# Kernel tuning notes

Hardware: AMD Instinct MI355X
Metric: run time of the kernel (lower is better)

Reference implementation:

```python
"""One inference step (prompt group + sample group) of a 4-layer hybrid decoder trunk.

Each layer: adaLN-modulated RMSNorm -> single combined input projection whose columns are split among
four parallel token mixers (Mamba-2 SSD, short gated conv, sliding-window GQA with sinks + ALiBi,
chunked gMLP spatial gating) plus four per-channel sigmoid merge gates -> per-branch projections to
D_MODEL -> gated sum -> one output projection -> gated residual; then adaLN-modulated RMSNorm ->
gated ConvFFN (causal depthwise width-3 conv between up-projection and SiLU gate) -> gated residual.
Final RMSNorm.

Inputs: x_prompt (BATCH, SEQ, D_MODEL), x_sample (DEC_BATCH, DEC_SEQ, D_MODEL),
c_prompt (BATCH, D_MODEL), c_sample (DEC_BATCH, D_MODEL), per-layer sample-group state:
  state_ssm      (DEPTH, DEC_BATCH, SSD_HEADS, SSD_HEAD_DIM, SSD_STATE)
  state_ssd_conv (DEPTH, DEC_BATCH, SSD_CONV-1, SSD_CONV_DIM)
  state_sc_conv  (DEPTH, DEC_BATCH, SC_CONV-1, SC_WIDTH)
  cache_k/cache_v (DEPTH, DEC_BATCH, min(WINDOW, PAST_LEN), ATTN_KV_HEADS, ATTN_HEAD_DIM)
  state_ffn_conv (DEPTH, DEC_BATCH, FFN_CONV-1, 2*D_FF)
then the weights.

Returns (y_prompt, y_sample,
  p_ssm (DEPTH,BATCH,H,P,N), p_ssd_conv (DEPTH,BATCH,3,SSD_CONV_DIM), p_sc_conv (DEPTH,BATCH,2,SC_WIDTH),
  p_k, p_v (DEPTH,BATCH,WINDOW,KVH,HD), p_ffn_conv (DEPTH,BATCH,2,2*D_FF),
  s_ssm, s_ssd_conv, s_sc_conv, s_k, s_v, s_ffn_conv (same layouts with DEC_BATCH),
  s_gm_v (DEPTH, DEC_BATCH, DEC_SEQ, GM_WIDTH): normalised gMLP v rows of the new chunk).
"""
import math
import jax
import jax.numpy as jnp
from jax import lax

D_MODEL = 1024
BATCH = 4
SEQ = 4096
DEPTH = 4
DEC_BATCH = 128
DEC_SEQ = 4
PAST_LEN = 8192

BRANCH_WIDTH = D_MODEL
N_BRANCH = 4
SSD_D_INNER = BRANCH_WIDTH
SSD_HEAD_DIM = 64
SSD_HEADS = SSD_D_INNER // SSD_HEAD_DIM
SSD_GROUPS = 4
SSD_STATE = 64
SSD_CONV = 4
SSD_CHUNK = 128
SSD_CONV_DIM = SSD_D_INNER + 2 * SSD_GROUPS * SSD_STATE
SC_WIDTH = BRANCH_WIDTH
SC_CONV = 3
ATTN_HEAD_DIM = 64
ATTN_HEADS = BRANCH_WIDTH // ATTN_HEAD_DIM
ATTN_KV_HEADS = 4
ATTN_GROUP = ATTN_HEADS // ATTN_KV_HEADS
WINDOW = 128
GM_WIDTH = BRANCH_WIDTH
GM_GROUPS = 8
GM_CHUNK = 128
D_FF = 2816
FFN_CONV = 3
EPS = 1e-6

IN_SIZES = (SSD_D_INNER, SSD_CONV_DIM, SSD_HEADS, 3 * SC_WIDTH, ATTN_HEADS * ATTN_HEAD_DIM,
            ATTN_KV_HEADS * ATTN_HEAD_DIM, ATTN_KV_HEADS * ATTN_HEAD_DIM, 2 * GM_WIDTH, N_BRANCH * D_MODEL)
IN_OFFSETS = tuple(sum(IN_SIZES[:i + 1]) for i in range(len(IN_SIZES) - 1))
D_IN = sum(IN_SIZES)


def rmsnorm(x, g):
    xf = x.astype(jnp.float32)
    xf = xf * lax.rsqrt(jnp.mean(xf * xf, axis=-1, keepdims=True) + EPS)
    return (xf * g.astype(jnp.float32)).astype(x.dtype)


def layernorm(x, g, b):
    xf = x.astype(jnp.float32)
    xc = xf - jnp.mean(xf, axis=-1, keepdims=True)
    xf = xc * lax.rsqrt(jnp.mean(xc * xc, axis=-1, keepdims=True) + EPS)
    return (xf * g.astype(jnp.float32) + b.astype(jnp.float32)).astype(x.dtype)


def causal_dwconv(x, w, prev, b=None):
    K = w.shape[0]
    L = x.shape[1]
    xp = jnp.concatenate([prev.astype(x.dtype), x], axis=1)
    y = xp[:, 0:L] * w[0]
    for j in range(1, K):
        y = y + xp[:, j:j + L] * w[j]
    if b is not None:
        y = y + b
    return y, xp[:, L:]


def ssd_scan(xdt, dtA, Bm, Cm, s0):
    '''Exact per-token SSD recurrence h_t = exp(dtA_t) h_{t-1} + B_t (dt_t x_t), y_t = C_t h_t,
    evaluated in chunks. xdt (b,l,h,p), dtA (b,l,h), Bm/Cm (b,l,g,n), s0 (b,h,p,n).'''
    f32 = jnp.float32
    b, l, h, p = xdt.shape
    g, n = Bm.shape[2], Bm.shape[3]
    r = h // g
    T = min(SSD_CHUNK, l)
    c = l // T
    X = xdt.astype(f32).reshape(b, c, T, g, r, p)
    Bc = Bm.astype(f32).reshape(b, c, T, g, n)
    Cc = Cm.astype(f32).reshape(b, c, T, g, n)
    A_cs = jnp.cumsum(dtA.astype(f32).reshape(b, c, T, g, r), axis=2)
    diff = A_cs[:, :, :, None] - A_cs[:, :, None, :]
    causal = jnp.tril(jnp.ones((T, T), dtype=bool))[None, None, :, :, None, None]
    Lmat = jnp.exp(jnp.where(causal, diff, -jnp.inf))
    CB = jnp.einsum('bctgn,bcsgn->bctsg', Cc, Bc)
    y_diag = jnp.einsum('bctsgr,bcsgrp->bctgrp', CB[..., None] * Lmat, X)
    decay_s = jnp.exp(A_cs[:, :, -1:] - A_cs)
    states = jnp.einsum('bcsgn,bcsgr,bcsgrp->bcgrpn', Bc, decay_s, X)
    chunk_decay = jnp.exp(A_cs[:, :, -1])

    def step(S, inp):
        st, dec = inp
        return S * dec[..., None, None] + st, S

    S0 = s0.astype(f32).reshape(b, g, r, p, n)
    S_fin, S_in = lax.scan(step, S0, (jnp.moveaxis(states, 1, 0), jnp.moveaxis(chunk_decay, 1, 0)))
    S_in = jnp.moveaxis(S_in, 0, 1)
    y_off = jnp.einsum('bctgn,bcgrpn,bctgr->bctgrp', Cc, S_in, jnp.exp(A_cs))
    y = (y_diag + y_off).reshape(b, l, h, p)
    return y, S_fin.reshape(b, h, p, n)


def ssd_mixer(z, xbc, dtr, conv_prev, ssm_prev, conv_w, conv_b, dt_bias, a_log, d_skip, norm_g):
    f32 = jnp.float32
    b, l = xbc.shape[:2]
    xbc, conv_new = causal_dwconv(xbc, conv_w, conv_prev, conv_b)
    xbc = jax.nn.silu(xbc)
    xs, Bm, Cm = jnp.split(xbc, [SSD_D_INNER, SSD_D_INNER + SSD_GROUPS * SSD_STATE], axis=-1)
    xh = xs.reshape(b, l, SSD_HEADS, SSD_HEAD_DIM).astype(f32)
    Bm = Bm.reshape(b, l, SSD_GROUPS, SSD_STATE)
    Cm = Cm.reshape(b, l, SSD_GROUPS, SSD_STATE)
    dt = jax.nn.softplus(dtr.astype(f32) + dt_bias.astype(f32))
    A = -jnp.exp(a_log.astype(f32))
    y, s_new = ssd_scan(xh * dt[..., None], dt * A, Bm, Cm, ssm_prev)
    y = y + xh * d_skip.astype(f32)[:, None]
    y = y.reshape(b, l, SSD_D_INNER) * jax.nn.silu(z.astype(f32))
    yg = y.reshape(b, l, SSD_GROUPS, SSD_D_INNER // SSD_GROUPS)
    yg = yg * lax.rsqrt(jnp.mean(yg * yg, axis=-1, keepdims=True) + EPS)
    y = yg.reshape(b, l, SSD_D_INNER) * norm_g.astype(f32)
    return y.astype(z.dtype), conv_new, s_new.astype(ssm_prev.dtype)


def shortconv_mixer(bcx, conv_prev, conv_w):
    Bg, Cg, xs = jnp.split(bcx, 3, axis=-1)
    y, conv_new = causal_dwconv(Cg * xs, conv_w, conv_prev)
    return Bg * y, conv_new


def alibi_slopes():
    return 2.0 ** (-8.0 * jnp.arange(1, ATTN_HEADS + 1, dtype=jnp.float32) / ATTN_HEADS)


def attn_core(q, k, v, dist, valid, sinks):
    f32 = jnp.float32
    slopes = alibi_slopes().reshape(ATTN_KV_HEADS, ATTN_GROUP)[:, :, None, None]
    s = jnp.einsum('bnqhgd,bnkhd->bnhgqk', q.astype(f32), k.astype(f32)) * (ATTN_HEAD_DIM ** -0.5)
    s = s - slopes * dist[:, None, None]
    s = jnp.where(valid[:, None, None], s, -jnp.inf)
    sink = sinks.astype(f32).reshape(ATTN_KV_HEADS, ATTN_GROUP)[:, :, None, None]
    m = jnp.maximum(jnp.max(s, axis=-1, keepdims=True), sink)
    pr = jnp.exp(s - m)
    pr = pr / (jnp.sum(pr, axis=-1, keepdims=True) + jnp.exp(sink - m))
    return jnp.einsum('bnhgqk,bnkhd->bnqhgd', pr, v.astype(f32))


def swa_prompt(q, k, v, sinks):
    b, l = q.shape[:2]
    nb = l // WINDOW
    qb = q.reshape(b, nb, WINDOW, ATTN_KV_HEADS, ATTN_GROUP, ATTN_HEAD_DIM)
    kb = k.reshape(b, nb, WINDOW, ATTN_KV_HEADS, ATTN_HEAD_DIM)
    vb = v.reshape(b, nb, WINDOW, ATTN_KV_HEADS, ATTN_HEAD_DIM)
    pad = ((0, 0), (1, 0), (0, 0), (0, 0), (0, 0))
    kk = jnp.concatenate([jnp.pad(kb, pad)[:, :-1], kb], axis=2)
    vv = jnp.concatenate([jnp.pad(vb, pad)[:, :-1], vb], axis=2)
    qpos = jnp.arange(WINDOW)
    kpos = jnp.arange(2 * WINDOW) - WINDOW
    dist = qpos[:, None] - kpos[None, :]
    band = (dist >= 0) & (dist <= WINDOW)
    blk = jnp.arange(nb)
    valid = band[None] & ((blk[:, None, None] > 0) | (kpos[None, None, :] >= 0))
    o = attn_core(qb, kk, vv, dist[None].astype(jnp.float32), valid, sinks)
    nbuf = min(WINDOW, l)
    return o.reshape(b, l, ATTN_HEADS * ATTN_HEAD_DIM).astype(q.dtype), k[:, l - nbuf:], v[:, l - nbuf:]


def swa_sample(q, k, v, k_buf, v_buf, sinks):
    b, l = q.shape[:2]
    nbuf = k_buf.shape[1]
    kk = jnp.concatenate([k_buf.astype(k.dtype), k], axis=1)
    vv = jnp.concatenate([v_buf.astype(v.dtype), v], axis=1)
    dist = (nbuf + jnp.arange(l))[:, None] - jnp.arange(nbuf + l)[None, :]
    valid = (dist >= 0) & (dist <= WINDOW)
    o = attn_core(q[:, None], kk[:, None], vv[:, None], dist[None].astype(jnp.float32), valid[None], sinks)
    return o.reshape(b, l, ATTN_HEADS * ATTN_HEAD_DIM).astype(q.dtype), kk[:, l:], vv[:, l:]


def gmlp_mixer(uv, ln_g, ln_b, w_s, b_s):
    uv = jax.nn.gelu(uv)
    u, v = jnp.split(uv, 2, axis=-1)
    v = layernorm(v, ln_g, ln_b)
    b, l = v.shape[:2]
    T = min(GM_CHUNK, l)
    c = l // T
    vg = v.reshape(b, c, T, GM_GROUPS, GM_WIDTH // GM_GROUPS)
    W = jnp.tril(w_s[:, :T, :T])
    mixed = jnp.einsum('gts,bcsgf->bctgf', W, vg) + b_s[:, :T].T[None, None, :, :, None]
    return u * mixed.reshape(b, l, GM_WIDTH).astype(u.dtype), v


def conv_ffn(h, conv_prev, w_up, conv_w, conv_b, w_down):
    up, conv_new = causal_dwconv(h @ w_up, conv_w, conv_prev, conv_b)
    a, g = jnp.split(up, 2, axis=-1)
    return (jax.nn.silu(a) * g) @ w_down, conv_new


def run_group(x, c, is_prompt, ssm_st, ssd_conv_st, sc_conv_st, k_st, v_st, ffn_conv_st,
              w_ada, b_ada, g_norm_mix, w_in, ssd_conv_w, ssd_conv_b, ssd_dt_bias, ssd_a_log, ssd_d,
              ssd_norm_g, sc_conv_w, attn_sinks, gm_ln_g, gm_ln_b, gm_w_s, gm_b_s, w_branch, w_o,
              g_norm_ffn, ffn_w_up, ffn_conv_w, ffn_conv_b, ffn_w_down, g_final):
    b, l = x.shape[:2]
    dtp = x.dtype
    new = [[] for _ in range(6 if is_prompt else 7)]
    for i in range(DEPTH):
        mod = (jax.nn.silu(c) @ w_ada[i] + b_ada[i])[:, None, :]
        sh1, sc1, ga1, sh2, sc2, ga2 = jnp.split(mod, 6, axis=-1)
        h = rmsnorm(x, g_norm_mix[i]) * (1 + sc1) + sh1
        z, xbc, dtr, bcx, q, k, v, uv, gates = jnp.split(h @ w_in[i], IN_OFFSETS, axis=-1)
        if is_prompt:
            ssm0 = jnp.zeros((b, SSD_HEADS, SSD_HEAD_DIM, SSD_STATE), dtp)
            ssdc0 = jnp.zeros((b, SSD_CONV - 1, SSD_CONV_DIM), dtp)
            scc0 = jnp.zeros((b, SC_CONV - 1, SC_WIDTH), dtp)
            ffc0 = jnp.zeros((b, FFN_CONV - 1, 2 * D_FF), dtp)
        else:
            ssm0, ssdc0, scc0, ffc0 = ssm_st[i], ssd_conv_st[i], sc_conv_st[i], ffn_conv_st[i]
        ya, ssdc1, ssm1 = ssd_mixer(z, xbc, dtr, ssdc0, ssm0, ssd_conv_w[i], ssd_conv_b[i],
                                    ssd_dt_bias[i], ssd_a_log[i], ssd_d[i], ssd_norm_g[i])
        yb, scc1 = shortconv_mixer(bcx, scc0, sc_conv_w[i])
        q = q.reshape(b, l, ATTN_KV_HEADS, ATTN_GROUP, ATTN_HEAD_DIM)
        k = k.reshape(b, l, ATTN_KV_HEADS, ATTN_HEAD_DIM)
        v = v.reshape(b, l, ATTN_KV_HEADS, ATTN_HEAD_DIM)
        if is_prompt:
            yc, k1, v1 = swa_prompt(q, k, v, attn_sinks[i])
        else:
            yc, k1, v1 = swa_sample(q, k, v, k_st[i], v_st[i], attn_sinks[i])
        yd, v_rows = gmlp_mixer(uv, gm_ln_g[i], gm_ln_b[i], gm_w_s[i], gm_b_s[i])
        branches = jnp.stack([ya, yb.astype(dtp), yc, yd], axis=2)
        proj = jnp.einsum('blif,ifd->blid', branches, w_branch[i])
        gate = jax.nn.sigmoid(gates.astype(jnp.float32)).reshape(b, l, N_BRANCH, D_MODEL)
        merged = jnp.sum(gate * proj, axis=2).astype(dtp)
        x = x + ga1 * (merged @ w_o[i])
        h2 = rmsnorm(x, g_norm_ffn[i]) * (1 + sc2) + sh2
        yf, ffc1 = conv_ffn(h2, ffc0, ffn_w_up[i], ffn_conv_w[i], ffn_conv_b[i], ffn_w_down[i])
        x = x + ga2 * yf
        vals = (ssm1, ssdc1, scc1, k1, v1, ffc1) if is_prompt else (ssm1, ssdc1, scc1, k1, v1, ffc1, v_rows)
        for lst, val in zip(new, vals):
            lst.append(val)
    return rmsnorm(x, g_final), tuple(jnp.stack(lst, axis=0) for lst in new)


def setup_inputs(seed: int = 0) -> dict:
    key = jax.random.key(seed)
    keys = iter(jax.random.split(key, 64))

    def nrm(shape, scale):
        return scale * jax.random.normal(next(keys), shape, jnp.float32)

    n_buf = min(WINDOW, PAST_LEN)
    dt0 = jnp.exp(jax.random.uniform(next(keys), (DEPTH, SSD_HEADS), jnp.float32,
                                     math.log(1e-3), math.log(1e-1)))
    a0 = jax.random.uniform(next(keys), (DEPTH, SSD_HEADS), jnp.float32, 1.0, 16.0)
    return {
        'x_prompt': nrm((BATCH, SEQ, D_MODEL), 1.0),
        'x_sample': nrm((DEC_BATCH, DEC_SEQ, D_MODEL), 1.0),
        'c_prompt': nrm((BATCH, D_MODEL), 1.0),
        'c_sample': nrm((DEC_BATCH, D_MODEL), 1.0),
        'state_ssm': nrm((DEPTH, DEC_BATCH, SSD_HEADS, SSD_HEAD_DIM, SSD_STATE), 0.1),
        'state_ssd_conv': nrm((DEPTH, DEC_BATCH, SSD_CONV - 1, SSD_CONV_DIM), 1.0),
        'state_sc_conv': nrm((DEPTH, DEC_BATCH, SC_CONV - 1, SC_WIDTH), 1.0),
        'cache_k': nrm((DEPTH, DEC_BATCH, n_buf, ATTN_KV_HEADS, ATTN_HEAD_DIM), 1.0),
        'cache_v': nrm((DEPTH, DEC_BATCH, n_buf, ATTN_KV_HEADS, ATTN_HEAD_DIM), 1.0),
        'state_ffn_conv': nrm((DEPTH, DEC_BATCH, FFN_CONV - 1, 2 * D_FF), 1.0),
        'w_ada': nrm((DEPTH, D_MODEL, 6 * D_MODEL), 0.5 * D_MODEL ** -0.5),
        'b_ada': nrm((DEPTH, 6 * D_MODEL), 0.02),
        'g_norm_mix': 1.0 + nrm((DEPTH, D_MODEL), 0.02),
        'w_in': nrm((DEPTH, D_MODEL, D_IN), D_MODEL ** -0.5),
        'ssd_conv_w': nrm((DEPTH, SSD_CONV, SSD_CONV_DIM), SSD_CONV ** -0.5),
        'ssd_conv_b': nrm((DEPTH, SSD_CONV_DIM), 0.02),
        'ssd_dt_bias': dt0 + jnp.log(-jnp.expm1(-dt0)),
        'ssd_a_log': jnp.log(a0),
        'ssd_d': 1.0 + nrm((DEPTH, SSD_HEADS), 0.1),
        'ssd_norm_g': 1.0 + nrm((DEPTH, SSD_D_INNER), 0.02),
        'sc_conv_w': nrm((DEPTH, SC_CONV, SC_WIDTH), SC_CONV ** -0.5),
        'attn_sinks': nrm((DEPTH, ATTN_HEADS), 0.5),
        'gm_ln_g': 1.0 + nrm((DEPTH, GM_WIDTH), 0.02),
        'gm_ln_b': nrm((DEPTH, GM_WIDTH), 0.02),
        'gm_w_s': nrm((DEPTH, GM_GROUPS, GM_CHUNK, GM_CHUNK), GM_CHUNK ** -0.5),
        'gm_b_s': 1.0 + nrm((DEPTH, GM_GROUPS, GM_CHUNK), 0.1),
        'w_branch': nrm((DEPTH, N_BRANCH, BRANCH_WIDTH, D_MODEL), BRANCH_WIDTH ** -0.5),
        'w_o': nrm((DEPTH, D_MODEL, D_MODEL), D_MODEL ** -0.5),
        'g_norm_ffn': 1.0 + nrm((DEPTH, D_MODEL), 0.02),
        'ffn_w_up': nrm((DEPTH, D_MODEL, 2 * D_FF), D_MODEL ** -0.5),
        'ffn_conv_w': nrm((DEPTH, FFN_CONV, 2 * D_FF), FFN_CONV ** -0.5),
        'ffn_conv_b': nrm((DEPTH, 2 * D_FF), 0.02),
        'ffn_w_down': nrm((DEPTH, D_FF, D_MODEL), D_FF ** -0.5),
        'g_final': 1.0 + nrm((D_MODEL,), 0.02),
    }


def reference(x_prompt, x_sample, c_prompt, c_sample, state_ssm, state_ssd_conv, state_sc_conv,
              cache_k, cache_v, state_ffn_conv, w_ada, b_ada, g_norm_mix, w_in, ssd_conv_w, ssd_conv_b,
              ssd_dt_bias, ssd_a_log, ssd_d, ssd_norm_g, sc_conv_w, attn_sinks, gm_ln_g, gm_ln_b,
              gm_w_s, gm_b_s, w_branch, w_o, g_norm_ffn, ffn_w_up, ffn_conv_w, ffn_conv_b, ffn_w_down,
              g_final):
    weights = (w_ada, b_ada, g_norm_mix, w_in, ssd_conv_w, ssd_conv_b, ssd_dt_bias, ssd_a_log, ssd_d,
               ssd_norm_g, sc_conv_w, attn_sinks, gm_ln_g, gm_ln_b, gm_w_s, gm_b_s, w_branch, w_o,
               g_norm_ffn, ffn_w_up, ffn_conv_w, ffn_conv_b, ffn_w_down, g_final)
    y_prompt, (p_ssm, p_ssd_conv, p_sc_conv, p_k, p_v, p_ffn_conv) = run_group(
        x_prompt, c_prompt, True, None, None, None, None, None, None, *weights)
    y_sample, (s_ssm, s_ssd_conv, s_sc_conv, s_k, s_v, s_ffn_conv, s_gm_v) = run_group(
        x_sample, c_sample, False, state_ssm, state_ssd_conv, state_sc_conv, cache_k, cache_v,
        state_ffn_conv, *weights)
    return (y_prompt, y_sample, p_ssm, p_ssd_conv, p_sc_conv, p_k, p_v, p_ffn_conv,
            s_ssm, s_ssd_conv, s_sc_conv, s_k, s_v, s_ffn_conv, s_gm_v)
```

## Files before the change

### kernel.hip

```cpp
#include <hip/hip_runtime.h>
#include <hip/hip_cooperative_groups.h>
#include <cstdio>
namespace cg = cooperative_groups;

typedef unsigned short bf16_t;
typedef short bf16x8 __attribute__((ext_vector_type(8)));
typedef float f32x4 __attribute__((ext_vector_type(4)));
typedef unsigned u32x4 __attribute__((ext_vector_type(4)));
typedef unsigned u32x2 __attribute__((ext_vector_type(2)));
#define LAS __attribute__((address_space(3)))

constexpr int NTOK = 16896, NPR = 16384;
constexpr int LDP = 13568;
constexpr int C_Z = 0, C_XBC = 1024, C_DTR = 2560, C_BCX = 2576, C_Q = 5648, C_K = 6672, C_V = 6928, C_UV = 7184, C_GATE = 9232, C_END = 13328;
constexpr int NCOND = 132;
constexpr float EPSF = 1e-6f;

constexpr size_t WS_WIN = 0;
constexpr size_t WS_WBR = WS_WIN + (size_t)4 * 13568 * 1024 * 2;
constexpr size_t WS_WO = WS_WBR + (size_t)16 * 1024 * 1024 * 2;
constexpr size_t WS_WUP = WS_WO + (size_t)4 * 1024 * 1024 * 2;
constexpr size_t WS_WDN = WS_WUP + (size_t)4 * 5632 * 1024 * 2;
constexpr size_t WS_WADA = WS_WDN + (size_t)4 * 1024 * 2816 * 2;
constexpr size_t WS_CACT = WS_WADA + (size_t)4 * 6144 * 1024 * 2;
constexpr size_t WS_MOD = WS_CACT + (size_t)256 * 1024 * 2;
constexpr size_t WS_H = WS_MOD + (size_t)4 * NCOND * 6144 * 4;
constexpr size_t WS_MSUM = WS_H + (size_t)NTOK * 1024 * 2;
constexpr size_t WS_PROJ = WS_MSUM + (size_t)NTOK * 1024 * 4;
constexpr size_t WS_END = WS_PROJ + (size_t)NTOK * LDP * 2;
constexpr size_t WS_BAR = WS_END;
constexpr size_t WS_SSDST = WS_WADA;
constexpr size_t WS_SSDDEC = WS_WADA + (size_t)4 * 32 * 16 * 4096 * 4;
constexpr size_t UP_BYTES = (size_t)NTOK * 5632 * 2;

constexpr size_t O_YP = 0, O_YS = 16777216, O_PSSM = O_YS + 524288, O_PSSDC = O_PSSM + 1048576, O_PSCC = O_PSSDC + 73728,
                 O_PK = O_PSCC + 32768, O_PV = O_PK + 524288, O_PFFC = O_PV + 524288, O_SSSM = O_PFFC + 180224,
                 O_SSSDC = O_SSSM + 33554432, O_SSCC = O_SSSDC + 2359296, O_SK = O_SSCC + 1048576, O_SV = O_SK + 16777216,
                 O_SFFC = O_SV + 16777216, O_SGMV = O_SFFC + 5767168, O_END = O_SGMV + 2097152;

struct Params { const float* in[34]; float* out; unsigned char* ws; int ph_lo, ph_hi; };

constexpr int LDS_BYTES = 155648;

__device__ __forceinline__ float bf2f(bf16_t v) { return __uint_as_float((unsigned)v << 16); }
__device__ __forceinline__ float bflo(unsigned v) { return __uint_as_float(v << 16); }
__device__ __forceinline__ float bfhi(unsigned v) { return __uint_as_float(v & 0xffff0000u); }
__device__ __forceinline__ unsigned pk2(float lo, float hi) { unsigned r; asm("v_cvt_pk_bf16_f32 %0, %1, %2" : "=v"(r) : "v"(lo), "v"(hi)); return r; }
__device__ __forceinline__ bf16_t f2bf(float f) { return (bf16_t)(pk2(f, 0.f) & 0xffffu); }
__device__ __forceinline__ float wave_sum(float v) {
#pragma unroll
    for (int o = 32; o > 0; o >>= 1) v += __shfl_xor(v, o);
    return v;
}
__device__ __forceinline__ int otid() { int t = threadIdx.x; asm volatile("" : "+v"(t)); return t; }
__device__ __forceinline__ float sigmoidf_(float x) { return 1.f / (1.f + __expf(-x)); }
__device__ __forceinline__ float siluf_(float x) { return x / (1.f + __expf(-x)); }
__device__ __forceinline__ float geluf_(float x) { const float u = 0.7978845608f * (x + 0.044715f * x * x * x); return x / (1.f + __expf(-2.f * u)); }
__device__ __forceinline__ float softplusf_(float x) { return fmaxf(x, 0.f) + log1pf(__expf(-fabsf(x))); }
__device__ __forceinline__ float silu_fast(float x) { return x * __builtin_amdgcn_rcpf(1.f + __expf(-x)); }
__device__ __forceinline__ float sigmoid_fast(float x) { return __builtin_amdgcn_rcpf(1.f + __expf(-x)); }
__device__ __forceinline__ float gelu_fast(float x) { const float u = 0.7978845608f * (x + 0.044715f * x * x * x); return x * __builtin_amdgcn_rcpf(1.f + __expf(-2.f * u)); }
__device__ __forceinline__ int cond_row(int r) { return r < NPR ? (r >> 12) : 4 + ((r - NPR) >> 2); }
__device__ __forceinline__ int seq_start(int r) { return r < NPR ? (r & ~4095) : NPR + ((r - NPR) & ~3); }

constexpr int BM = 256, BK = 64, HALF = 128, HTB = HALF * BK * 2;
__device__ __forceinline__ int lds_byte(int r, int c) { const int st = (r >> 4) * 2 + (c >> 5), rr = r & 15, cc = c & 31, ob = rr * 64 + cc * 2; return st * 1024 + (ob ^ (((ob >> 9) & 1) << 5)); }
__device__ __forceinline__ void stage_rc(int b, int& R, int& C) { const int st = b / 1024, sb = b % 1024, swz = sb ^ (((sb >> 9) & 1) << 5); R = (st >> 1) * 16 + swz / 64; C = (st & 1) * 32 + (swz % 64) / 2; }
__device__ __forceinline__ int perm32(int rho) { const int n = rho >> 4, i = rho & 15; return 8 * (i >> 2) + 4 * n + (i & 3); }

struct Unit { int pm, pn, z; };
struct Gemm { const bf16_t* A; const bf16_t* Bt; int lda, ldb, K, nM, nN; int ao0, ao1, ao2, ao3; size_t zB; };
__device__ __forceinline__ int gemm_aofs(const Gemm& g, int z) { return z == 0 ? g.ao0 : (z == 1 ? g.ao1 : (z == 2 ? g.ao2 : g.ao3)); }

template <int ZN> __device__ __forceinline__ bool unit_next(const Gemm& g, int i, Unit& u) {
    const int tile = i / ZN; u.z = i - tile * ZN;
    const long L = (long)tile * gridDim.x + blockIdx.x; const int nwg = g.nM * g.nN; if (L >= nwg) return false;
    int wgid = (int)L; { const int q = nwg / 8, r = nwg % 8, xcd = wgid % 8, off = wgid / 8; wgid = (xcd < r ? xcd * (q + 1) : r * (q + 1) + (xcd - r) * q) + off; }
    const int nig = 8 * g.nN, gid = wgid / nig, fm = gid * 8, gsz = (g.nM - fm) < 8 ? (g.nM - fm) : 8;
    u.pm = fm + ((wgid % nig) % gsz); u.pn = (wgid % nig) / gsz; return true;
}

template <class Epi, int ZN>
__device__ __forceinline__ void gemm_phase(LAS unsigned char* lds, const Gemm g, const Epi& E) {
    const int tid = otid(), wid = __builtin_amdgcn_readfirstlane(tid >> 6), lane = tid & 63, wr = wid >> 2, wc = wid & 3, fr = lane & 15, fq = lane >> 4;
    const int K = g.K, nt = K / BK;
    unsigned voffA[2], voffB[2];
#pragma unroll
    for (int i = 0; i < 2; ++i) { int R, C; stage_rc(tid * 16 + i * 8192, R, C); const int Rb = Epi::PERM ? ((R & ~31) + perm32(R & 31)) : R;
        voffA[i] = (unsigned)(R * g.lda + C) * 2u; voffB[i] = (unsigned)(Rb * g.ldb + C) * 2u; }
    const size_t kstep = (size_t)(BK * 2);
    const size_t hstepA = (size_t)HALF * g.lda * 2, hstepB = (size_t)HALF * g.ldb * 2;
    const size_t tstepA = 2 * hstepA, tstepB = 2 * hstepB;
    const unsigned ldsw = (unsigned)wid * 1024u;
    const int aoff = lds_byte(wr * 64 + fr, fq * 8), boff = lds_byte(wc * 32 + fr, fq * 8);
#define PG8_SA(b, h) (((b) * 2 + (h)) * HTB)
#define PG8_SB(b, h) ((4 + (b) * 2 + (h)) * HTB)
#define PG8_STAGE(bufoff, gbase, voff) do { _Pragma("unroll") for (int _i = 0; _i < 2; ++_i) \
        __builtin_amdgcn_global_load_lds((const unsigned*)((const char*)(gbase) + (voff)[_i]), (LAS unsigned*)(lds + (bufoff) + ldsw + _i * 8192), 16, 0, 0); } while (0)
#define PG8_LDA(dst, b, h) do { _Pragma("unroll") for (int m = 0; m < 4; ++m) _Pragma("unroll") for (int k = 0; k < 2; ++k) dst[m][k] = *(const LAS bf16x8*)(lds + PG8_SA(b, h) + aoff + m * 2048 + k * 1024); } while (0)
#define PG8_LDB(dst, b, h) do { _Pragma("unroll") for (int n = 0; n < 2; ++n) _Pragma("unroll") for (int k = 0; k < 2; ++k) dst[n][k] = *(const LAS bf16x8*)(lds + PG8_SB(b, h) + boff + n * 2048 + k * 1024); } while (0)
#define PG8_MMA(ai, bj, At, Bt) do { __builtin_amdgcn_s_setprio(1); _Pragma("unroll") for (int m = 0; m < 4; ++m) _Pragma("unroll") for (int n = 0; n < 2; ++n) _Pragma("unroll") for (int k = 0; k < 2; ++k) \
        acc[ai][bj][m][n] = __builtin_amdgcn_mfma_f32_16x16x32_bf16(Bt[n][k], At[m][k], acc[ai][bj][m][n], 0, 0, 0); __builtin_amdgcn_s_setprio(0); } while (0)
#define PG8_WAIT_V(n) asm volatile("s_waitcnt vmcnt(" #n ")" ::: "memory")
#define PG8_WAIT_L(n) asm volatile("s_waitcnt lgkmcnt(" #n ")" ::: "memory")
#define PG8_BAR __builtin_amdgcn_s_barrier()
#define PG8_SCHED __builtin_amdgcn_sched_barrier(0)
    Unit cur, nxt; int ui = 0;
    if (!unit_next<ZN>(g, 0, cur)) return;
    f32x4 acc[2][2][4][2];
#pragma unroll
    for (int a = 0; a < 2; ++a)
#pragma unroll
        for (int b = 0; b < 2; ++b)
#pragma unroll
            for (int m = 0; m < 4; ++m)
#pragma unroll
                for (int n = 0; n < 2; ++n) acc[a][b][m][n] = (f32x4){0.f, 0.f, 0.f, 0.f};
    bf16x8 At[4][2], B0[2][2], B1[2][2];
    const char* cA = (const char*)g.A + (size_t)cur.pm * tstepA + (size_t)gemm_aofs(g, cur.z) * 2;
    const char* cB = (const char*)g.Bt + (size_t)cur.pn * tstepB + (size_t)cur.z * g.zB * 2;
    PG8_WAIT_V(0);
    PG8_STAGE(PG8_SB(0, 0), cB, voffB); PG8_STAGE(PG8_SA(0, 0), cA, voffA); PG8_STAGE(PG8_SB(0, 1), cB + hstepB, voffB); PG8_STAGE(PG8_SA(0, 1), cA + hstepA, voffA);
    if (wr == 1) PG8_BAR;
    PG8_WAIT_V(4); PG8_BAR;
    PG8_STAGE(PG8_SB(1, 0), cB + kstep, voffB); PG8_STAGE(PG8_SA(1, 0), cA + kstep, voffA); PG8_STAGE(PG8_SB(1, 1), cB + hstepB + kstep, voffB);
    PG8_WAIT_V(6); PG8_BAR;
    for (;;) {
        const bool has_next = unit_next<ZN>(g, ui + 1, nxt);
        const char* nA = has_next ? (const char*)g.A + (size_t)nxt.pm * tstepA + (size_t)gemm_aofs(g, nxt.z) * 2 : cA;
        const char* nB = has_next ? (const char*)g.Bt + (size_t)nxt.pn * tstepB + (size_t)nxt.z * g.zB * 2 : cB;
        for (int t = 0; t < nt; t += 2) {
            const bool last = (t == nt - 2);
            const char* a1 = cA + (size_t)(t + 1) * kstep;
            const char* a2 = last ? nA : cA + (size_t)(t + 2) * kstep; const char* b2 = last ? nB : cB + (size_t)(t + 2) * kstep;
            const char* a3 = a2 + kstep; const char* b3 = b2 + kstep;
            PG8_LDB(B0, 0, 0); PG8_SCHED; PG8_LDA(At, 0, 0); PG8_STAGE(PG8_SA(1, 1), a1 + hstepA, voffA);
            PG8_WAIT_L(8); PG8_BAR; PG8_WAIT_L(0); PG8_MMA(0, 0, At, B0); PG8_BAR; PG8_SCHED;
            PG8_LDB(B1, 0, 1); PG8_STAGE(PG8_SB(0, 0), b2, voffB);
            PG8_BAR; PG8_WAIT_L(0); PG8_MMA(0, 1, At, B1); PG8_BAR;
            PG8_LDA(At, 0, 1); PG8_STAGE(PG8_SA(0, 0), a2, voffA);
            PG8_BAR; PG8_WAIT_L(0); PG8_MMA(1, 0, At, B0); PG8_BAR; PG8_SCHED;
            PG8_STAGE(PG8_SB(0, 1), b2 + hstepB, voffB);
            PG8_WAIT_V(6); PG8_BAR; PG8_MMA(1, 1, At, B1); PG8_BAR;
            PG8_LDB(B0, 1, 0); PG8_SCHED; PG8_LDA(At, 1, 0); PG8_STAGE(PG8_SA(0, 1), a2 + hstepA, voffA);
            PG8_WAIT_L(8); PG8_BAR; PG8_WAIT_L(0); PG8_MMA(0, 0, At, B0); PG8_BAR; PG8_SCHED;
            PG8_LDB(B1, 1, 1); PG8_STAGE(PG8_SB(1, 0), b3, voffB);
            PG8_BAR; PG8_WAIT_L(0); PG8_MMA(0, 1, At, B1); PG8_BAR;
            PG8_LDA(At, 1, 1); PG8_STAGE(PG8_SA(1, 0), a3, voffA);
            PG8_BAR; PG8_WAIT_L(0); PG8_MMA(1, 0, At, B0); PG8_BAR; PG8_SCHED;
            PG8_STAGE(PG8_SB(1, 1), b3 + hstepB, voffB);
            PG8_WAIT_V(6); PG8_BAR; PG8_MMA(1, 1, At, B1); PG8_BAR;
        }
        E(acc, cur, wr, wc, fr, fq);
        if (!has_next) break;
#pragma unroll
        for (int a = 0; a < 2; ++a)
#pragma unroll
            for (int b = 0; b < 2; ++b)
#pragma unroll
                for (int m = 0; m < 4; ++m)
#pragma unroll
                    for (int n = 0; n < 2; ++n) acc[a][b][m][n] = (f32x4){0.f, 0.f, 0.f, 0.f};
        cur = nxt; cA = nA; cB = nB; ++ui;
    }
    PG8_WAIT_V(0);
    if (wr == 0) PG8_BAR;
    PG8_BAR;
#undef PG8_SA
#undef PG8_SB
#undef PG8_STAGE
#undef PG8_LDA
#undef PG8_LDB
#undef PG8_MMA
#undef PG8_WAIT_V
#undef PG8_WAIT_L
#undef PG8_BAR
#undef PG8_SCHED
}

struct EpiMod {
    static constexpr bool PERM = false;
    float* mod; const float* bada;
    __device__ __forceinline__ void operator()(const f32x4 (&acc)[2][2][4][2], const Unit& u, int wr, int wc, int fr, int fq) const {
#pragma unroll
        for (int ai = 0; ai < 2; ++ai)
#pragma unroll
            for (int m = 0; m < 4; ++m) { const int r = u.pm * BM + ai * HALF + wr * 64 + m * 16 + fr; if (r >= NCOND) continue;
#pragma unroll
                for (int bj = 0; bj < 2; ++bj)
#pragma unroll
                    for (int n = 0; n < 2; ++n) { const int c = u.pn * BM + bj * HALF + wc * 32 + n * 16 + fq * 4; const int layer = c / 6144, cc = c - layer * 6144;
                        const f32x4 b = *(const f32x4*)(bada + c); *(f32x4*)(mod + ((size_t)(layer * NCOND + r)) * 6144 + cc) = acc[ai][bj][m][n] + b; } }
    }
};
struct EpiProj {
    static constexpr bool PERM = true;
    bf16_t* O;
    __device__ __forceinline__ void operator()(const f32x4 (&acc)[2][2][4][2], const Unit& u, int wr, int wc, int fr, int fq) const {
#pragma unroll
        for (int bj = 0; bj < 2; ++bj) { const int c = u.pn * BM + bj * HALF + wc * 32 + fq * 8; const int mode = (c >= C_GATE) ? 2 : (c >= C_UV ? 1 : 0);
#pragma unroll
            for (int ai = 0; ai < 2; ++ai)
#pragma unroll
                for (int m = 0; m < 4; ++m) { const int r = u.pm * BM + ai * HALF + wr * 64 + m * 16 + fr;
                    float v[8];
#pragma unroll
                    for (int i = 0; i < 8; ++i) { float x = acc[ai][bj][m][i >> 2][i & 3]; v[i] = mode == 2 ? sigmoid_fast(x) : (mode == 1 ? gelu_fast(x) : x); }
                    u32x4 o; o[0] = pk2(v[0], v[1]); o[1] = pk2(v[2], v[3]); o[2] = pk2(v[4], v[5]); o[3] = pk2(v[6], v[7]);
                    *(u32x4*)(O + (size_t)r * LDP + c) = o; } }
    }
};
struct EpiUp {
    static constexpr bool PERM = true;
    bf16_t* O;
    __device__ __forceinline__ void operator()(const f32x4 (&acc)[2][2][4][2], const Unit& u, int wr, int wc, int fr, int fq) const {
#pragma unroll
        for (int bj = 0; bj < 2; ++bj) { const int c = u.pn * BM + bj * HALF + wc * 32 + fq * 8;
#pragma unroll
            for (int ai = 0; ai < 2; ++ai)
#pragma unroll
                for (int m = 0; m < 4; ++m) { const int r = u.pm * BM + ai * HALF + wr * 64 + m * 16 + fr;
                    const f32x4 a = acc[ai][bj][m][0], b = acc[ai][bj][m][1];
                    u32x4 o; o[0] = pk2(a[0], a[1]); o[1] = pk2(a[2], a[3]); o[2] = pk2(b[0], b[1]); o[3] = pk2(b[2], b[3]);
                    *(u32x4*)(O + (size_t)r * 5632 + c) = o; } }
    }
};
struct EpiBranch {
    static constexpr bool PERM = true;
    const bf16_t* proj; float* msum; bf16_t* merged;
    __device__ __forceinline__ void operator()(const f32x4 (&acc)[2][2][4][2], const Unit& u, int wr, int wc, int fr, int fq) const {
        const int z = u.z;
#pragma unroll
        for (int bj = 0; bj < 2; ++bj) { const int c = u.pn * BM + bj * HALF + wc * 32 + fq * 8;
#pragma unroll
            for (int ai = 0; ai < 2; ++ai)
#pragma unroll
                for (int m = 0; m < 4; ++m) { const int r = u.pm * BM + ai * HALF + wr * 64 + m * 16 + fr;
                    const u32x4 gv = *(const u32x4*)(proj + (size_t)r * LDP + C_GATE + z * 1024 + c);
                    float* mp = msum + (size_t)r * 1024 + c;
                    f32x4 s0 = (f32x4){0.f, 0.f, 0.f, 0.f}, s1 = s0;
                    if (z > 0) { s0 = *(const f32x4*)mp; s1 = *(const f32x4*)(mp + 4); }
                    const f32x4 a = acc[ai][bj][m][0], b = acc[ai][bj][m][1];
                    s0[0] += bflo(gv[0]) * a[0]; s0[1] += bfhi(gv[0]) * a[1]; s0[2] += bflo(gv[1]) * a[2]; s0[3] += bfhi(gv[1]) * a[3];
                    s1[0] += bflo(gv[2]) * b[0]; s1[1] += bfhi(gv[2]) * b[1]; s1[2] += bflo(gv[3]) * b[2]; s1[3] += bfhi(gv[3]) * b[3];
                    if (z < 3) { *(f32x4*)mp = s0; *(f32x4*)(mp + 4) = s1; }
                    else { u32x4 o; o[0] = pk2(s0[0], s0[1]); o[1] = pk2(s0[2], s0[3]); o[2] = pk2(s1[0], s1[1]); o[3] = pk2(s1[2], s1[3]);
                        *(u32x4*)(merged + (size_t)r * 1024 + c) = o; } } }
    }
};
struct EpiResid {
    static constexpr bool PERM = false;
    const float* xin_p; const float* xin_s; float* xout; const float* ga;
    __device__ __forceinline__ void operator()(const f32x4 (&acc)[2][2][4][2], const Unit& u, int wr, int wc, int fr, int fq) const {
#pragma unroll
        for (int ai = 0; ai < 2; ++ai)
#pragma unroll
            for (int m = 0; m < 4; ++m) { const int r = u.pm * BM + ai * HALF + wr * 64 + m * 16 + fr;
                const float* xr = r < NPR ? xin_p + (size_t)r * 1024 : xin_s + (size_t)(r - NPR) * 1024;
                const float* gr = ga + (size_t)cond_row(r) * 6144;
#pragma unroll
                for (int bj = 0; bj < 2; ++bj)
#pragma unroll
                    for (int n = 0; n < 2; ++n) { const int c = u.pn * BM + bj * HALF + wc * 32 + n * 16 + fq * 4;
                        const f32x4 xv = *(const f32x4*)(xr + c), gv = *(const f32x4*)(gr + c);
                        *(f32x4*)(xout + (size_t)r * 1024 + c) = xv + gv * acc[ai][bj][m][n]; } }
    }
};

struct CTile { const float* src; bf16_t* dst; int K, N, k0, n0; };
__device__ __forceinline__ CTile conv_decode(const Params& P, int t) {
    constexpr int T_IN = 3392, T_BR = 1024, T_O = 256, T_UP = 1408, T_DN = 704, T_ADA = 1536, T_L = T_IN + T_BR + T_O + T_UP + T_DN + T_ADA;
    const int layer = t / T_L; int r = t - layer * T_L; CTile c;
    if (r < T_IN) { c.src = P.in[13] + (size_t)layer * 1024 * 13328; c.dst = (bf16_t*)(P.ws + WS_WIN) + (size_t)layer * 13568 * 1024; c.K = 1024; c.N = 13328; c.k0 = (r / 212) * 64; c.n0 = (r % 212) * 64; return c; }
    r -= T_IN;
    if (r < T_BR) { const int br = r >> 8, q = r & 255; c.src = P.in[26] + (size_t)(layer * 4 + br) * 1048576; c.dst = (bf16_t*)(P.ws + WS_WBR) + (size_t)(layer * 4 + br) * 1048576; c.K = 1024; c.N = 1024; c.k0 = (q >> 4) * 64; c.n0 = (q & 15) * 64; return c; }
    r -= T_BR;
    if (r < T_O) { c.src = P.in[27] + (size_t)layer * 1048576; c.dst = (bf16_t*)(P.ws + WS_WO) + (size_t)layer * 1048576; c.K = 1024; c.N = 1024; c.k0 = (r >> 4) * 64; c.n0 = (r & 15) * 64; return c; }
    r -= T_O;
    if (r < T_UP) { c.src = P.in[29] + (size_t)layer * 1024 * 5632; c.dst = (bf16_t*)(P.ws + WS_WUP) + (size_t)layer * 5632 * 1024; c.K = 1024; c.N = 5632; c.k0 = (r / 88) * 64; c.n0 = (r % 88) * 64; return c; }
    r -= T_UP;
    if (r < T_DN) { c.src = P.in[32] + (size_t)layer * 2816 * 1024; c.dst = (bf16_t*)(P.ws + WS_WDN) + (size_t)layer * 1024 * 2816; c.K = 2816; c.N = 1024; c.k0 = (r >> 4) * 64; c.n0 = (r & 15) * 64; return c; }
    r -= T_DN;
    c.src = P.in[10] + (size_t)layer * 1024 * 6144; c.dst = (bf16_t*)(P.ws + WS_WADA) + (size_t)layer * 6144 * 1024; c.K = 1024; c.N = 6144; c.k0 = (r / 96) * 64; c.n0 = (r % 96) * 64; return c;
}
__device__ void phase_convert(const Params& P, float* T) {
    constexpr int NT = 4 * 8320;
    const int tid = otid();
    int t = blockIdx.x;
    CTile cur = conv_decode(P, t < NT ? t : 0);
    float v[8], nv[8];
#pragma unroll
    for (int e = 0; e < 8; ++e) { const int idx = tid + e * 512, k = idx >> 6, n = idx & 63; v[e] = (t < NT && cur.n0 + n < cur.N) ? cur.src[(size_t)(cur.k0 + k) * cur.N + cur.n0 + n] : 0.f; }
    for (; t < NT; t += gridDim.x) {
        const int tn = t + gridDim.x; const bool hn = tn < NT; const CTile nxt = conv_decode(P, hn ? tn : 0);
#pragma unroll
        for (int e = 0; e < 8; ++e) { const int idx = tid + e * 512, k = idx >> 6, n = idx & 63; nv[e] = (hn && nxt.n0 + n < nxt.N) ? nxt.src[(size_t)(nxt.k0 + k) * nxt.N + nxt.n0 + n] : 0.f; }
#pragma unroll
        for (int e = 0; e < 8; ++e) { const int idx = tid + e * 512, k = idx >> 6, n = idx & 63; T[k * 65 + n] = v[e]; }
        __syncthreads();
        { const int n = tid >> 3, kc = (tid & 7) * 8; float x[8];
#pragma unroll
          for (int j = 0; j < 8; ++j) x[j] = T[(kc + j) * 65 + n];
          u32x4 o; o[0] = pk2(x[0], x[1]); o[1] = pk2(x[2], x[3]); o[2] = pk2(x[4], x[5]); o[3] = pk2(x[6], x[7]);
          *(u32x4*)(cur.dst + (size_t)(cur.n0 + n) * cur.K + cur.k0 + kc) = o; }
        __syncthreads();
#pragma unroll
        for (int e = 0; e < 8; ++e) v[e] = nv[e];
        cur = nxt;
    }
    bf16_t* cact = (bf16_t*)(P.ws + WS_CACT);
    for (int i = blockIdx.x * 512 + otid(); i < 256 * 1024; i += gridDim.x * 512) {
        const int r = i >> 10, c = i & 1023; float v = 0.f;
        if (r < 4) v = siluf_(P.in[2][r * 1024 + c]); else if (r < NCOND) v = siluf_(P.in[3][(r - 4) * 1024 + c]);
        cact[i] = f2bf(v);
    }
}

__device__ void phase_norm(const float* xp, const float* xs, const float* g, const float* modL, int shofs, int scofs, bf16_t* hout) {
    const int tid = otid(); const int w = tid >> 6, lane = tid & 63;
    for (int r = blockIdx.x * 8 + w; r < NTOK; r += gridDim.x * 8) {
        const float* x = r < NPR ? xp + (size_t)r * 1024 : xs + (size_t)(r - NPR) * 1024;
        const float* mr = modL + (size_t)cond_row(r) * 6144;
        f32x4 v[4]; float ss = 0.f;
#pragma unroll
        for (int i = 0; i < 4; ++i) { v[i] = *(const f32x4*)(x + i * 256 + lane * 4); ss += v[i][0] * v[i][0] + v[i][1] * v[i][1] + v[i][2] * v[i][2] + v[i][3] * v[i][3]; }
        ss = wave_sum(ss); const float rs = rsqrtf(ss * (1.f / 1024.f) + EPSF);
#pragma unroll
        for (int i = 0; i < 4; ++i) { const int c = i * 256 + lane * 4;
            const f32x4 gv = *(const f32x4*)(g + c), sc = *(const f32x4*)(mr + scofs + c), sh = *(const f32x4*)(mr + shofs + c);
            f32x4 o = v[i] * rs * gv * (sc + 1.f) + sh;
            u32x2 pk; pk[0] = pk2(o[0], o[1]); pk[1] = pk2(o[2], o[3]);
            *(u32x2*)(hout + (size_t)r * 1024 + c) = pk; }
    }
}
__device__ void phase_final_norm(float* x, const float* g) {
    const int tid = otid(); const int w = tid >> 6, lane = tid & 63;
    for (int r = blockIdx.x * 8 + w; r < NTOK; r += gridDim.x * 8) {
        float* xr = x + (size_t)r * 1024; f32x4 v[4]; float ss = 0.f;
#pragma unroll
        for (int i = 0; i < 4; ++i) { v[i] = *(const f32x4*)(xr + i * 256 + lane * 4); ss += v[i][0] * v[i][0] + v[i][1] * v[i][1] + v[i][2] * v[i][2] + v[i][3] * v[i][3]; }
        ss = wave_sum(ss); const float rs = rsqrtf(ss * (1.f / 1024.f) + EPSF);
#pragma unroll
        for (int i = 0; i < 4; ++i) { const int c = i * 256 + lane * 4; const f32x4 gv = *(const f32x4*)(g + c); *(f32x4*)(xr + c) = v[i] * rs * gv; }
    }
}

template <int MODE>
__device__ void ssd_item(const Params& P, int layer, int item, float* L) {
    const int tid = otid(), w = tid >> 6, lane = tid & 63;
    bf16_t* proj = (bf16_t*)(P.ws + WS_PROJ);
    float* states = (float*)(P.ws + WS_SSDST); float* decs = (float*)(P.ws + WS_SSDDEC);
    int r0, nsteps, half, seq0, b = 0, c = 0, sb = 0;
    if (MODE == 2) { sb = item >> 1; half = item & 1; r0 = NPR + sb * 4; nsteps = 4; seq0 = r0; }
    else { b = item >> 6; c = (item >> 1) & 31; half = item & 1; r0 = b * 4096 + c * 128; nsteps = 128; seq0 = b * 4096; }
    float* XS = L; float* ZS = XS + 16 * 512; float* BS = ZS + 16 * 512; float* CS = BS + 16 * 128; float* DTS = CS + 16 * 128; float* DAS = DTS + 128; float* SSQ = DAS + 128;
    const float* cw = P.in[14] + (size_t)layer * 4 * 1536; const float* cb = P.in[15] + (size_t)layer * 1536;
    const float* prev = P.in[5] + ((size_t)(layer * 128 + sb)) * 3 * 1536;
    const int hd = half * 8 + w, gl = w >> 2;
    float h[64];
    if (MODE == 0) {
#pragma unroll
        for (int n = 0; n < 64; ++n) h[n] = 0.f;
    } else {
        const float* s0p = (MODE == 1) ? states + ((size_t)((b * 32 + c) * 16 + hd)) * 4096 + lane * 64
                                       : P.in[4] + ((size_t)((layer * 128 + sb) * 16 + hd)) * 4096 + lane * 64;
#pragma unroll
        for (int n4 = 0; n4 < 16; ++n4) { const f32x4 v = *(const f32x4*)(s0p + n4 * 4); h[n4 * 4] = v[0]; h[n4 * 4 + 1] = v[1]; h[n4 * 4 + 2] = v[2]; h[n4 * 4 + 3] = v[3]; }
    }
    const float Dh = P.in[18][layer * 16 + hd];
    float decp = 1.f;
    for (int s0 = 0; s0 < nsteps; s0 += 16) {
        const int ns = (nsteps - s0) < 16 ? (nsteps - s0) : 16;
        __syncthreads();
        for (int idx = tid; idx < ns * 768; idx += 512) {
            const int t = idx / 768, ch = idx - t * 768;
            int cx;
            if (ch < 512) cx = half * 512 + ch; else if (ch < 640) cx = 1024 + half * 128 + (ch - 512); else cx = 1280 + half * 128 + (ch - 640);
            float a = cb[cx];
#pragma unroll
            for (int k = 0; k < 4; ++k) { const int step = s0 + t - 3 + k, rr = r0 + step; float raw;
                if (rr >= seq0) raw = bf2f(proj[(size_t)rr * LDP + C_XBC + cx]);
                else raw = (MODE == 2) ? prev[(3 + step) * 1536 + cx] : 0.f;
                a += cw[k * 1536 + cx] * raw; }
            a = siluf_(a);
            if (ch < 512) { XS[t * 512 + ch] = a; if (MODE != 0) ZS[t * 512 + ch] = bf2f(proj[(size_t)(r0 + s0 + t) * LDP + C_Z + cx]); }
            else if (ch < 640) BS[t * 128 + ch - 512] = a; else CS[t * 128 + ch - 640] = a;
        }
        if (tid < ns * 8) { const int t = tid >> 3, ww = tid & 7, hh = half * 8 + ww;
            const float dt = softplusf_(bf2f(proj[(size_t)(r0 + s0 + t) * LDP + C_DTR + hh]) + P.in[16][layer * 16 + hh]);
            DTS[t * 8 + ww] = dt; DAS[t * 8 + ww] = __expf(-dt * __expf(P.in[17][layer * 16 + hh])); }
        __syncthreads();
        for (int t = 0; t < ns; ++t) {
            const float a = DAS[t * 8 + w], dt = DTS[t * 8 + w], xv = XS[t * 512 + w * 64 + lane], xd = xv * dt; decp *= a;
            const f32x4* B4 = (const f32x4*)(BS + t * 128 + gl * 64);
#pragma unroll
            for (int n4 = 0; n4 < 16; ++n4) { const f32x4 bv = B4[n4];
                h[n4 * 4] = a * h[n4 * 4] + xd * bv[0]; h[n4 * 4 + 1] = a * h[n4 * 4 + 1] + xd * bv[1]; h[n4 * 4 + 2] = a * h[n4 * 4 + 2] + xd * bv[2]; h[n4 * 4 + 3] = a * h[n4 * 4 + 3] + xd * bv[3]; }
            if (MODE != 0) {
                const f32x4* C4 = (const f32x4*)(CS + t * 128 + gl * 64); float y0 = 0.f, y1 = 0.f;
#pragma unroll
                for (int n4 = 0; n4 < 16; ++n4) { const f32x4 cv = C4[n4]; y0 += h[n4 * 4] * cv[0] + h[n4 * 4 + 2] * cv[2]; y1 += h[n4 * 4 + 1] * cv[1] + h[n4 * 4 + 3] * cv[3]; }
                float y = y0 + y1 + Dh * xv; y *= siluf_(ZS[t * 512 + w * 64 + lane]);
                const float sq = wave_sum(y * y); if (lane == 0) SSQ[(s0 + t) * 8 + w] = sq;
                proj[(size_t)(r0 + s0 + t) * LDP + C_Z + hd * 64 + lane] = f2bf(y);
            }
        }
    }
    if (MODE == 0) {
        float* sp = states + ((size_t)((b * 32 + c) * 16 + hd)) * 4096 + lane * 64;
#pragma unroll
        for (int n4 = 0; n4 < 16; ++n4) *(f32x4*)(sp + n4 * 4) = (f32x4){h[n4 * 4], h[n4 * 4 + 1], h[n4 * 4 + 2], h[n4 * 4 + 3]};
        if (lane == 0) decs[(b * 32 + c) * 16 + hd] = decp;
    }
    if (MODE == 2) {
        float* sp = P.out + O_SSSM + ((size_t)((layer * 128 + sb) * 16 + hd)) * 4096 + lane * 64;
#pragma unroll
        for (int n4 = 0; n4 < 16; ++n4) *(f32x4*)(sp + n4 * 4) = (f32x4){h[n4 * 4], h[n4 * 4 + 1], h[n4 * 4 + 2], h[n4 * 4 + 3]};
    }
    if (MODE != 0) {
        __syncthreads();
        const float ng = P.in[19][layer * 1024 + hd * 64 + lane];
        for (int t = 0; t < nsteps; ++t) {
            const float tot = SSQ[t * 8 + gl * 4] + SSQ[t * 8 + gl * 4 + 1] + SSQ[t * 8 + gl * 4 + 2] + SSQ[t * 8 + gl * 4 + 3];
            const float sc = rsqrtf(tot * (1.f / 256.f) + EPSF) * ng;
            bf16_t* ap = proj + (size_t)(r0 + t) * LDP + C_Z + hd * 64 + lane; *ap = f2bf(bf2f(*ap) * sc);
        }
    }
}

__device__ __forceinline__ int xt_idx(int row, int t) { return row * 136 + ((((t >> 3) ^ ((row >> 3) & 15)) << 3) | (t & 7)); }
__device__ __forceinline__ void ssd_stage_dt(const Params& P, int layer, const bf16_t* proj, size_t r0, int g, float* DT, float* ACS, int tid) {
    { const int hh = tid >> 7, t = tid & 127, hd = g * 4 + hh;
      const float dt = softplusf_(bf2f(proj[(r0 + t) * LDP + C_DTR + hd]) + P.in[16][layer * 16 + hd]);
      DT[hh * 128 + t] = dt; ACS[hh * 128 + t] = -dt * __expf(P.in[17][layer * 16 + hd]); }
    __syncthreads();
    if (tid < 256) { const int hh = tid >> 6, l = tid & 63; const float a0 = ACS[hh * 128 + 2 * l], a1 = ACS[hh * 128 + 2 * l + 1]; float sum = a0 + a1;
#pragma unroll
        for (int o = 1; o < 64; o <<= 1) { const float v = __shfl_up(sum, o); if (l >= o) sum += v; }
        ACS[hh * 128 + 2 * l] = sum - a1; ACS[hh * 128 + 2 * l + 1] = sum; }
    __syncthreads();
}
template <int PASS>
__device__ __forceinline__ void ssd_stage_conv(const Params& P, int layer, const bf16_t* proj, size_t r0, bool first, int g, const float* DT, const float* ACS, bf16_t* XT4, bf16_t* Bx, bf16_t* Cs, int tid) {
    const int slot = tid & 63, seg = tid >> 6;
    if (slot < (PASS ? 48 : 40)) {
        int cx; if (slot < 32) cx = g * 256 + slot * 8; else if (slot < 40) cx = 1024 + g * 64 + (slot - 32) * 8; else cx = 1280 + g * 64 + (slot - 40) * 8;
        const float* cw = P.in[14] + (size_t)layer * 4 * 1536 + cx; const float* cb = P.in[15] + (size_t)layer * 1536 + cx;
        float wt[4][8], bb[8], win[3][8];
#pragma unroll
        for (int k = 0; k < 4; ++k) { const f32x4 a = *(const f32x4*)(cw + k * 1536), c = *(const f32x4*)(cw + k * 1536 + 4);
#pragma unroll
            for (int i = 0; i < 4; ++i) { wt[k][i] = a[i]; wt[k][4 + i] = c[i]; } }
        { const f32x4 a = *(const f32x4*)cb, c = *(const f32x4*)(cb + 4);
#pragma unroll
          for (int i = 0; i < 4; ++i) { bb[i] = a[i]; bb[4 + i] = c[i]; } }
        const int t0 = seg * 16;
#pragma unroll
        for (int k = 0; k < 3; ++k) { u32x4 raw = (u32x4){0u, 0u, 0u, 0u};
            if (!(first && seg == 0)) raw = *(const u32x4*)(proj + (r0 + t0 - 3 + k) * LDP + C_XBC + cx);
#pragma unroll
            for (int i = 0; i < 4; ++i) { win[k][2 * i] = bflo(raw[i]); win[k][2 * i + 1] = bfhi(raw[i]); } }
        u32x4 cur4[4], nxt4[4];
#pragma unroll
        for (int q = 0; q < 4; ++q) { cur4[q] = *(const u32x4*)(proj + (r0 + t0 + q) * LDP + C_XBC + cx); nxt4[q] = cur4[q]; }
        for (int gq = 0; gq < 4; ++gq) {
            if (gq < 3) {
#pragma unroll
                for (int q = 0; q < 4; ++q) nxt4[q] = *(const u32x4*)(proj + (r0 + t0 + gq * 4 + 4 + q) * LDP + C_XBC + cx); }
#pragma unroll
            for (int q = 0; q < 4; ++q) {
                const int t = t0 + gq * 4 + q; const u32x4 raw = cur4[q];
                float cur[8], o[8];
#pragma unroll
                for (int i = 0; i < 4; ++i) { cur[2 * i] = bflo(raw[i]); cur[2 * i + 1] = bfhi(raw[i]); }
#pragma unroll
                for (int i = 0; i < 8; ++i) { o[i] = siluf_(bb[i] + wt[0][i] * win[0][i] + wt[1][i] * win[1][i] + wt[2][i] * win[2][i] + wt[3][i] * cur[i]); win[0][i] = win[1][i]; win[1][i] = win[2][i]; win[2][i] = cur[i]; }
                if (slot < 32) { const int hh = slot >> 3, p0 = (slot & 7) * 8; float sc = DT[hh * 128 + t]; if (PASS == 0) sc *= __expf(ACS[hh * 128 + 127] - ACS[hh * 128 + t]);
#pragma unroll
                    for (int i = 0; i < 8; ++i) XT4[xt_idx(hh * 64 + p0 + i, t)] = f2bf(o[i] * sc); }
                else if (slot < 40) { const int n0 = (slot - 32) * 8;
                    if (PASS == 0) {
#pragma unroll
                        for (int i = 0; i < 8; ++i) Bx[xt_idx(n0 + i, t)] = f2bf(o[i]); }
                    else { u32x4 pk; pk[0] = pk2(o[0], o[1]); pk[1] = pk2(o[2], o[3]); pk[2] = pk2(o[4], o[5]); pk[3] = pk2(o[6], o[7]); *(u32x4*)(Bx + t * 72 + n0) = pk; } }
                else { const int n0 = (slot - 40) * 8; u32x4 pk; pk[0] = pk2(o[0], o[1]); pk[1] = pk2(o[2], o[3]); pk[2] = pk2(o[4], o[5]); pk[3] = pk2(o[6], o[7]); *(u32x4*)(Cs + t * 72 + n0) = pk; }
            }
#pragma unroll
            for (int q = 0; q < 4; ++q) cur4[q] = nxt4[q];
        }
    }
}
__device__ void ssd_pass1_item(const Params& P, int layer, int item, unsigned char* lds) {
    const int tid = otid(), w = __builtin_amdgcn_readfirstlane(tid >> 6), lane = tid & 63, fr = lane & 15, fq = lane >> 4;
    const int b = item >> 7, c = (item >> 2) & 31, g = item & 3; const size_t r0 = (size_t)b * 4096 + (size_t)c * 128;
    const bf16_t* proj = (const bf16_t*)(P.ws + WS_PROJ);
    float* states = (float*)(P.ws + WS_SSDST); float* decs = (float*)(P.ws + WS_SSDDEC);
    bf16_t* XT4 = (bf16_t*)lds; bf16_t* BT = XT4 + 256 * 136; float* DT = (float*)(BT + 64 * 136); float* ACS = DT + 512;
    __syncthreads();
    ssd_stage_dt(P, layer, proj, r0, g, DT, ACS, tid);
    ssd_stage_conv<0>(P, layer, proj, r0, c == 0, g, DT, ACS, XT4, BT, nullptr, tid);
    __syncthreads();
    const int hh = w >> 1, pb = (w & 1) * 2;
    f32x4 acc[2][4];
#pragma unroll
    for (int pi = 0; pi < 2; ++pi)
#pragma unroll
        for (int nt = 0; nt < 4; ++nt) acc[pi][nt] = (f32x4){0.f, 0.f, 0.f, 0.f};
#pragma unroll
    for (int ks = 0; ks < 4; ++ks) { bf16x8 a[2];
#pragma unroll
        for (int pi = 0; pi < 2; ++pi) a[pi] = *(const bf16x8*)(XT4 + xt_idx(hh * 64 + (pb + pi) * 16 + fr, ks * 32 + fq * 8));
#pragma unroll
        for (int nt = 0; nt < 4; ++nt) { const bf16x8 bv = *(const bf16x8*)(BT + xt_idx(nt * 16 + fr, ks * 32 + fq * 8));
#pragma unroll
            for (int pi = 0; pi < 2; ++pi) acc[pi][nt] = __builtin_amdgcn_mfma_f32_16x16x32_bf16(a[pi], bv, acc[pi][nt], 0, 0, 0); } }
    float* sp = states + ((size_t)((b * 32 + c) * 16 + g * 4 + hh)) * 4096;
#pragma unroll
    for (int pi = 0; pi < 2; ++pi)
#pragma unroll
        for (int nt = 0; nt < 4; ++nt)
#pragma unroll
            for (int j = 0; j < 4; ++j) sp[((pb + pi) * 16 + fq * 4 + j) * 64 + nt * 16 + fr] = acc[pi][nt][j];
    if (tid < 4) decs[(b * 32 + c) * 16 + g * 4 + tid] = __expf(ACS[tid * 128 + 127]);
}
__device__ void ssd_pass3_item(const Params& P, int layer, int item, unsigned char* lds) {
    const int tid = otid(), w = __builtin_amdgcn_readfirstlane(tid >> 6), lane = tid & 63, fr = lane & 15, fq = lane >> 4;
    const int b = item >> 7, c = (item >> 2) & 31, g = item & 3; const size_t r0 = (size_t)b * 4096 + (size_t)c * 128;
    bf16_t* proj = (bf16_t*)(P.ws + WS_PROJ);
    const float* states = (const float*)(P.ws + WS_SSDST);
    bf16_t* Cs = (bf16_t*)lds; bf16_t* Bs = Cs + 128 * 72; bf16_t* Sin = Bs; bf16_t* XT4 = Bs + 128 * 72; bf16_t* Ms = XT4 + 256 * 136; float* DT = (float*)(Ms + 128 * 136); float* ACS = DT + 512;
    __syncthreads();
    ssd_stage_dt(P, layer, proj, r0, g, DT, ACS, tid);
    ssd_stage_conv<1>(P, layer, proj, r0, c == 0, g, DT, ACS, XT4, Bs, Cs, tid);
    __syncthreads();
    f32x4 CB[8];
#pragma unroll
    for (int st = 0; st < 8; ++st) { CB[st] = (f32x4){0.f, 0.f, 0.f, 0.f};
        if (st <= w) {
#pragma unroll
            for (int ks = 0; ks < 2; ++ks) { const bf16x8 a = *(const bf16x8*)(Cs + (16 * w + fr) * 72 + ks * 32 + fq * 8), bv = *(const bf16x8*)(Bs + (16 * st + fr) * 72 + ks * 32 + fq * 8);
                CB[st] = __builtin_amdgcn_mfma_f32_16x16x32_bf16(a, bv, CB[st], 0, 0, 0); } } }
    float ssq[4] = {0.f, 0.f, 0.f, 0.f};
    const int nks = (w >> 1) + 1;
    bf16_t* zrow[4];
#pragma unroll
    for (int j = 0; j < 4; ++j) zrow[j] = proj + (r0 + 16 * w + fq * 4 + j) * LDP + C_Z + g * 256 + fr;
    f32x4 sna, snc;
    { const float* sp = states + ((size_t)((b * 32 + c) * 16 + g * 4)) * 4096 + (tid >> 3) * 64 + (tid & 7) * 8; sna = *(const f32x4*)sp; snc = *(const f32x4*)(sp + 4); }
    for (int hh = 0; hh < 4; ++hh) {
        const int hd = g * 4 + hh;
        __syncthreads();
        { const int p = tid >> 3, n0 = (tid & 7) * 8;
          u32x4 pk; pk[0] = pk2(sna[0], sna[1]); pk[1] = pk2(sna[2], sna[3]); pk[2] = pk2(snc[0], snc[1]); pk[3] = pk2(snc[2], snc[3]);
          *(u32x4*)(Sin + p * 72 + n0) = pk;
          if (hh < 3) { const float* sp = states + ((size_t)((b * 32 + c) * 16 + hd + 1)) * 4096 + p * 64 + n0; sna = *(const f32x4*)sp; snc = *(const f32x4*)(sp + 4); } }
        float acs_t[4];
#pragma unroll
        for (int j = 0; j < 4; ++j) acs_t[j] = ACS[hh * 128 + 16 * w + fq * 4 + j];
#pragma unroll
        for (int st = 0; st < 8; ++st) { if (st <= (w | 1)) { const float acs_s = ACS[hh * 128 + 16 * st + fr];
#pragma unroll
            for (int j = 0; j < 4; ++j) { const int t = 16 * w + fq * 4 + j, sx = 16 * st + fr; const float v = (st <= w && sx <= t) ? CB[st][j] * __expf(acs_t[j] - acs_s) : 0.f; Ms[t * 136 + sx] = f2bf(v); } } }
        __syncthreads();
        bf16_t zv[4][4];
#pragma unroll
        for (int j = 0; j < 4; ++j)
#pragma unroll
            for (int pt = 0; pt < 4; ++pt) zv[j][pt] = *(zrow[j] + hh * 64 + pt * 16);
        f32x4 yd[4], yo[4];
#pragma unroll
        for (int pt = 0; pt < 4; ++pt) { yd[pt] = (f32x4){0.f, 0.f, 0.f, 0.f}; yo[pt] = (f32x4){0.f, 0.f, 0.f, 0.f}; }
        for (int ks = 0; ks < nks; ++ks) { const bf16x8 a = *(const bf16x8*)(Ms + (16 * w + fr) * 136 + ks * 32 + fq * 8);
#pragma unroll
            for (int pt = 0; pt < 4; ++pt) { const bf16x8 bv = *(const bf16x8*)(XT4 + xt_idx(hh * 64 + pt * 16 + fr, ks * 32 + fq * 8)); yd[pt] = __builtin_amdgcn_mfma_f32_16x16x32_bf16(a, bv, yd[pt], 0, 0, 0); } }
#pragma unroll
        for (int ks = 0; ks < 2; ++ks) { const bf16x8 a = *(const bf16x8*)(Cs + (16 * w + fr) * 72 + ks * 32 + fq * 8);
#pragma unroll
            for (int pt = 0; pt < 4; ++pt) { const bf16x8 bv = *(const bf16x8*)(Sin + (pt * 16 + fr) * 72 + ks * 32 + fq * 8); yo[pt] = __builtin_amdgcn_mfma_f32_16x16x32_bf16(a, bv, yo[pt], 0, 0, 0); } }
        const float Dh = P.in[18][layer * 16 + hd];
#pragma unroll
        for (int j = 0; j < 4; ++j) { const int t = 16 * w + fq * 4 + j; const float et = __expf(acs_t[j]), idt = 1.f / DT[hh * 128 + t];
#pragma unroll
            for (int pt = 0; pt < 4; ++pt) { const int p = pt * 16 + fr; const float x = bf2f(XT4[xt_idx(hh * 64 + p, t)]) * idt;
                bf16_t* zp = zrow[j] + hh * 64 + pt * 16;
                float y = yd[pt][j] + et * yo[pt][j] + Dh * x; y *= silu_fast(bf2f(zv[j][pt])); ssq[j] += y * y; *zp = f2bf(y); } }
    }
    asm volatile("s_waitcnt vmcnt(0)" ::: "memory");
    const float* ng = P.in[19] + layer * 1024 + g * 256 + fr;
#pragma unroll
    for (int j = 0; j < 4; ++j) { float v = ssq[j];
#pragma unroll
        for (int o = 8; o > 0; o >>= 1) v += __shfl_xor(v, o);
        ssq[j] = rsqrtf(v * (1.f / 256.f) + EPSF); }
    for (int hb = 0; hb < 16; hb += 4) { bf16_t yv[4][4]; float gv[4];
#pragma unroll
        for (int q = 0; q < 4; ++q) { gv[q] = ng[(hb + q) * 16];
#pragma unroll
            for (int j = 0; j < 4; ++j) yv[q][j] = *(zrow[j] + (hb + q) * 16); }
#pragma unroll
        for (int q = 0; q < 4; ++q)
#pragma unroll
            for (int j = 0; j < 4; ++j) *(zrow[j] + (hb + q) * 16) = f2bf(bf2f(yv[q][j]) * ssq[j] * gv[q]); }
}
__device__ void phase_ssd_scan(const Params& P, int layer) {
    float* states = (float*)(P.ws + WS_SSDST); const float* decs = (const float*)(P.ws + WS_SSDDEC);
    for (int e = blockIdx.x * 512 + otid(); e < 4 * 16 * 4096; e += gridDim.x * 512) {
        const int b = e >> 16, hd = (e >> 12) & 15, pn = e & 4095; float carry = 0.f;
        float st[32], dc[32];
#pragma unroll
        for (int c = 0; c < 32; ++c) { st[c] = states[((size_t)((b * 32 + c) * 16 + hd)) * 4096 + pn]; dc[c] = decs[(b * 32 + c) * 16 + hd]; }
#pragma unroll
        for (int c = 0; c < 32; ++c) { states[((size_t)((b * 32 + c) * 16 + hd)) * 4096 + pn] = carry; carry = carry * dc[c] + st[c]; }
        P.out[O_PSSM + ((size_t)((layer * 4 + b) * 16 + hd)) * 4096 + pn] = carry;
    }
}

__device__ void attn_prompt_item(const Params& P, int layer, int item, unsigned char* lds, bool dry = false) {
    const int tid = otid(), w = tid >> 6, lane = tid & 63, fr = lane & 15, fq = lane >> 4;
    const int b = item >> 7, nb = (item >> 2) & 31, kvh = item & 3;
    bf16_t* proj = (bf16_t*)(P.ws + WS_PROJ);
    bf16_t* Ks = (bf16_t*)lds;
    bf16_t* Vt = Ks + 256 * 72;
    bf16_t* Pw = Vt + 64 * 280 + w * 16 * 168;
    const long rowK0 = (long)b * 4096 + (long)(nb - 1) * 128;
    const bf16_t* qbase = proj + ((size_t)b * 4096 + (size_t)nb * 128 + w * 16 + fr) * LDP + C_Q + kvh * 256 + fq * 8;
    bf16x8 qa[2], qn[2];
#pragma unroll
    for (int ks = 0; ks < 2; ++ks) { qa[ks] = *(const bf16x8*)(qbase + ks * 32); qn[ks] = qa[ks]; }
    __syncthreads();
#pragma unroll
    for (int idx = tid; idx < 2048; idx += 512) { const int kj = idx >> 3, seg = idx & 7; u32x4 v = (u32x4){0u, 0u, 0u, 0u};
        if (nb > 0 || kj >= 128) v = *(const u32x4*)(proj + (size_t)(rowK0 + kj) * LDP + C_K + kvh * 64 + seg * 8);
        *(u32x4*)(Ks + kj * 72 + seg * 8) = v; }
#pragma unroll
    for (int idx = tid; idx < 2048; idx += 512) { const int seg = idx >> 8, kj = idx & 255; u32x4 v = (u32x4){0u, 0u, 0u, 0u};
        if (nb > 0 || kj >= 128) v = *(const u32x4*)(proj + (size_t)(rowK0 + kj) * LDP + C_V + kvh * 64 + seg * 8);
#pragma unroll
        for (int i = 0; i < 8; ++i) Vt[(seg * 8 + i) * 280 + kj] = (bf16_t)((v[i >> 1] >> ((i & 1) * 16)) & 0xffffu); }
    for (int idx = tid; idx < 64 * 24; idx += 512) { const int d = idx / 24, cc = 256 + idx % 24; Vt[d * 280 + cc] = 0; }
    for (int i = lane; i < 384; i += 64) Pw[(i / 24) * 168 + 144 + i % 24] = 0;
    __syncthreads();
    const int q0 = w * 16;
    const size_t qrow0 = (size_t)b * 4096 + (size_t)nb * 128 + q0;
    for (int gi = 0; gi < 4; ++gi) {
        const int hq = kvh * 4 + gi;
        const float slope = exp2f(-0.5f * (float)(hq + 1));
        const float sink = P.in[21][layer * 16 + hq];
        if (gi < 3) {
#pragma unroll
            for (int ks = 0; ks < 2; ++ks) qn[ks] = *(const bf16x8*)(qbase + (gi + 1) * 64 + ks * 32); }
        f32x4 S[9];
#pragma unroll
        for (int nt = 0; nt < 9; ++nt) { f32x4 a = (f32x4){0.f, 0.f, 0.f, 0.f}; const bf16_t* kp = Ks + (q0 + nt * 16 + fr) * 72 + fq * 8;
#pragma unroll
            for (int ks = 0; ks < 2; ++ks) { const bf16x8 kb = *(const bf16x8*)(kp + ks * 32); a = __builtin_amdgcn_mfma_f32_16x16x32_bf16(qa[ks], kb, a, 0, 0, 0); }
            S[nt] = a; }
        float mx[4] = {-INFINITY, -INFINITY, -INFINITY, -INFINITY};
#pragma unroll
        for (int nt = 0; nt < 9; ++nt)
#pragma unroll
            for (int j = 0; j < 4; ++j) { const int dist = (fq * 4 + j) - (nt * 16 + fr) + 128; const bool valid = dist >= 0 && dist <= 128 && (nb > 0 || (q0 + nt * 16 + fr) >= 128);
                const float s = valid ? S[nt][j] * 0.125f - slope * (float)dist : -INFINITY; S[nt][j] = s; mx[j] = fmaxf(mx[j], s); }
        float inv[4];
#pragma unroll
        for (int j = 0; j < 4; ++j) { float m = mx[j];
#pragma unroll
            for (int o = 8; o > 0; o >>= 1) m = fmaxf(m, __shfl_xor(m, o));
            m = fmaxf(m, sink); float sum = 0.f;
#pragma unroll
            for (int nt = 0; nt < 9; ++nt) { const float p = __expf(S[nt][j] - m); S[nt][j] = p; sum += p; }
#pragma unroll
            for (int o = 8; o > 0; o >>= 1) sum += __shfl_xor(sum, o);
            inv[j] = 1.f / (sum + __expf(sink - m)); }
#pragma unroll
        for (int nt = 0; nt < 9; ++nt)
#pragma unroll
            for (int j = 0; j < 4; ++j) Pw[(fq * 4 + j) * 168 + nt * 16 + fr] = f2bf(S[nt][j]);
        asm volatile("s_waitcnt lgkmcnt(0)" ::: "memory"); __builtin_amdgcn_wave_barrier();
        f32x4 O[4];
#pragma unroll
        for (int dt = 0; dt < 4; ++dt) O[dt] = (f32x4){0.f, 0.f, 0.f, 0.f};
#pragma unroll
        for (int ks = 0; ks < 5; ++ks) { const bf16x8 pa = *(const bf16x8*)(Pw + fr * 168 + ks * 32 + fq * 8);
#pragma unroll
            for (int dt = 0; dt < 4; ++dt) { const bf16x8 vb = *(const bf16x8*)(Vt + (dt * 16 + fr) * 280 + q0 + ks * 32 + fq * 8); O[dt] = __builtin_amdgcn_mfma_f32_16x16x32_bf16(pa, vb, O[dt], 0, 0, 0); } }
        asm volatile("s_waitcnt lgkmcnt(0)" ::: "memory"); __builtin_amdgcn_wave_barrier();
#pragma unroll
        for (int dt = 0; dt < 4; ++dt)
#pragma unroll
            for (int j = 0; j < 4; ++j) { if (!dry) proj[(qrow0 + fq * 4 + j) * LDP + C_Q + hq * 64 + dt * 16 + fr] = f2bf(O[dt][j] * inv[j]); }
        qa[0] = qn[0]; qa[1] = qn[1];
    }
    if (nb == 31) {
        for (int idx = tid; idx < 128 * 64; idx += 512) { const int t = idx >> 6, d = idx & 63; const size_t row = (size_t)b * 4096 + 3968 + t;
            const size_t o = ((size_t)((layer * 4 + b) * 128 + t)) * 256 + kvh * 64 + d;
            P.out[O_PK + o] = bf2f(proj[row * LDP + C_K + kvh * 64 + d]); P.out[O_PV + o] = bf2f(proj[row * LDP + C_V + kvh * 64 + d]); }
    }
}
__device__ void attn_sample_item(const Params& P, int layer, int item, float* L, bool dry = false) {
    const int tid = otid(), w = tid >> 6, lane = tid & 63;
    const int sb = item >> 2, kvh = item & 3, r0 = NPR + sb * 4;
    bf16_t* proj = (bf16_t*)(P.ws + WS_PROJ);
    float* Kf = L; float* Vf = Kf + 132 * 65; float* Q = Vf + 132 * 65; float* Sc = Q + 16 * 64;
    const float* ck = P.in[7] + ((size_t)(layer * 128 + sb)) * 128 * 256; const float* cv = P.in[8] + ((size_t)(layer * 128 + sb)) * 128 * 256;
    __syncthreads();
    {
        f32x4 kq[4], vq[4];
#pragma unroll
        for (int i = 0; i < 4; ++i) { const int idx = tid + i * 512, j = idx >> 4, d4 = (idx & 15) * 4; kq[i] = *(const f32x4*)(ck + (size_t)j * 256 + kvh * 64 + d4); vq[i] = *(const f32x4*)(cv + (size_t)j * 256 + kvh * 64 + d4); }
#pragma unroll
        for (int i = 0; i < 4; ++i) { const int idx = tid + i * 512, j = idx >> 4, d4 = (idx & 15) * 4;
#pragma unroll
            for (int e = 0; e < 4; ++e) { Kf[j * 65 + d4 + e] = kq[i][e]; Vf[j * 65 + d4 + e] = vq[i][e]; }
            if (j >= 4) { const size_t o = ((size_t)((layer * 128 + sb) * 128 + (j - 4))) * 256 + kvh * 64 + d4; *(f32x4*)(P.out + O_SK + o) = kq[i]; *(f32x4*)(P.out + O_SV + o) = vq[i]; } }
        if (tid < 256) { const int j = 128 + (tid >> 6), d = tid & 63; const float kv = bf2f(proj[(size_t)(r0 + j - 128) * LDP + C_K + kvh * 64 + d]), vv = bf2f(proj[(size_t)(r0 + j - 128) * LDP + C_V + kvh * 64 + d]);
            Kf[j * 65 + d] = kv; Vf[j * 65 + d] = vv; const size_t o = ((size_t)((layer * 128 + sb) * 128 + (j - 4))) * 256 + kvh * 64 + d; P.out[O_SK + o] = kv; P.out[O_SV + o] = vv; }
    }
    for (int idx = tid; idx < 1024; idx += 512) { const int qr = idx >> 6, d = idx & 63; Q[idx] = bf2f(proj[(size_t)(r0 + (qr >> 2)) * LDP + C_Q + (kvh * 4 + (qr & 3)) * 64 + d]); }
    __syncthreads();
    for (int idx = tid; idx < 16 * 132; idx += 512) { const int qr = idx / 132, j = idx - qr * 132; const int dist = 128 + (qr >> 2) - j; float s = -INFINITY;
        if (dist >= 0 && dist <= 128) { float a = 0.f;
#pragma unroll 8
            for (int d = 0; d < 64; ++d) a += Q[qr * 64 + d] * Kf[j * 65 + d];
            s = a * 0.125f - exp2f(-0.5f * (float)(kvh * 4 + (qr & 3) + 1)) * (float)dist; }
        Sc[qr * 136 + j] = s; }
    __syncthreads();
    for (int rr = 0; rr < 2; ++rr) { const int qr = w * 2 + rr; const float sink = P.in[21][layer * 16 + kvh * 4 + (qr & 3)];
        float v0 = Sc[qr * 136 + lane], v1 = Sc[qr * 136 + 64 + lane], v2 = lane < 4 ? Sc[qr * 136 + 128 + lane] : -INFINITY;
        float m = fmaxf(fmaxf(v0, v1), v2);
#pragma unroll
        for (int o = 32; o > 0; o >>= 1) m = fmaxf(m, __shfl_xor(m, o));
        m = fmaxf(m, sink);
        v0 = __expf(v0 - m); v1 = __expf(v1 - m); v2 = __expf(v2 - m);
        const float sum = wave_sum(v0 + v1 + v2); const float inv = 1.f / (sum + __expf(sink - m));
        Sc[qr * 136 + lane] = v0 * inv; Sc[qr * 136 + 64 + lane] = v1 * inv; if (lane < 4) Sc[qr * 136 + 128 + lane] = v2 * inv; }
    __syncthreads();
    for (int idx = tid; idx < 1024; idx += 512) { const int qr = idx >> 6, d = idx & 63; float o = 0.f;
        for (int j = 0; j < 132; ++j) o += Sc[qr * 136 + j] * Vf[j * 65 + d];
        if (!dry) proj[(size_t)(r0 + (qr >> 2)) * LDP + C_Q + (kvh * 4 + (qr & 3)) * 64 + d] = f2bf(o); }
}

__device__ void gmlp_prompt_item(const Params& P, int layer, int item, unsigned char* lds, bool dry = false) {
    const int tid = otid(), w = tid >> 6, lane = tid & 63, fr = lane & 15, fq = lane >> 4;
    const int b = item >> 8, chn = (item >> 3) & 31, g = item & 7;
    const size_t r0 = (size_t)b * 4096 + (size_t)chn * 128;
    bf16_t* proj = (bf16_t*)(P.ws + WS_PROJ);
    bf16_t* VT = (bf16_t*)lds; bf16_t* Wt = VT + 128 * 136; float* MU = (float*)(Wt + 128 * 136); float* RS = MU + 128;
    __syncthreads();
#pragma unroll
    for (int hb = 0; hb < 2; ++hb) { u32x4 av[8], cv8[8];
#pragma unroll
        for (int i = 0; i < 8; ++i) { const bf16_t* vp = proj + (r0 + w * 16 + hb * 8 + i) * LDP + C_UV + 1024 + lane * 16; av[i] = *(const u32x4*)vp; cv8[i] = *(const u32x4*)(vp + 8); }
#pragma unroll
        for (int i = 0; i < 8; ++i) { const int t = w * 16 + hb * 8 + i; float s = 0.f, sq = 0.f;
#pragma unroll
            for (int k = 0; k < 4; ++k) { float x0 = bflo(av[i][k]), x1 = bfhi(av[i][k]), x2 = bflo(cv8[i][k]), x3 = bfhi(cv8[i][k]); s += x0 + x1 + x2 + x3; sq += x0 * x0 + x1 * x1 + x2 * x2 + x3 * x3; }
            s = wave_sum(s); sq = wave_sum(sq);
            if (lane == 0) { const float mean = s * (1.f / 1024.f); const float var = fmaxf(sq * (1.f / 1024.f) - mean * mean, 0.f); MU[t] = mean; RS[t] = rsqrtf(var + EPSF); } } }
    const float* Wg = P.in[24] + ((size_t)(layer * 8 + g)) * 16384;
#pragma unroll
    for (int idx = tid; idx < 4096; idx += 512) { const int t = idx >> 5, s4 = (idx & 31) * 4; const f32x4 wv = *(const f32x4*)(Wg + t * 128 + s4);
        u32x2 o; o[0] = pk2(s4 <= t ? wv[0] : 0.f, s4 + 1 <= t ? wv[1] : 0.f); o[1] = pk2(s4 + 2 <= t ? wv[2] : 0.f, s4 + 3 <= t ? wv[3] : 0.f);
        *(u32x2*)(Wt + t * 136 + s4) = o; }
    __syncthreads();
    const float* lg = P.in[22] + layer * 1024 + g * 128; const float* lb = P.in[23] + layer * 1024 + g * 128;
#pragma unroll
    for (int idx = tid; idx < 2048; idx += 512) { const int s = idx & 127, fs = idx >> 7; const u32x4 v = *(const u32x4*)(proj + (r0 + s) * LDP + C_UV + 1024 + g * 128 + fs * 8);
        const float mu = MU[s], rs = RS[s];
#pragma unroll
        for (int i = 0; i < 8; ++i) { const int f = fs * 8 + i; const float x = (i & 1) ? bfhi(v[i >> 1]) : bflo(v[i >> 1]); VT[f * 136 + s] = f2bf((x - mu) * rs * lg[f] + lb[f]); } }
    __syncthreads();
    f32x4 acc[8];
#pragma unroll
    for (int ft = 0; ft < 8; ++ft) acc[ft] = (f32x4){0.f, 0.f, 0.f, 0.f};
    const int nks = (16 * w + 15) / 32 + 1;
    for (int ks = 0; ks < nks; ++ks) { const bf16x8 a = *(const bf16x8*)(Wt + (w * 16 + fr) * 136 + ks * 32 + fq * 8);
#pragma unroll
        for (int ft = 0; ft < 8; ++ft) { const bf16x8 bb = *(const bf16x8*)(VT + (ft * 16 + fr) * 136 + ks * 32 + fq * 8); acc[ft] = __builtin_amdgcn_mfma_f32_16x16x32_bf16(a, bb, acc[ft], 0, 0, 0); } }
    bf16_t uv[4][8]; float bsv[4];
#pragma unroll
    for (int j = 0; j < 4; ++j) { const int t = w * 16 + fq * 4 + j; bsv[j] = P.in[25][(layer * 8 + g) * 128 + t];
#pragma unroll
        for (int ft = 0; ft < 8; ++ft) uv[j][ft] = proj[(r0 + t) * LDP + C_UV + g * 128 + ft * 16 + fr]; }
#pragma unroll
    for (int j = 0; j < 4; ++j) { const int t = w * 16 + fq * 4 + j;
#pragma unroll
        for (int ft = 0; ft < 8; ++ft) { if (!dry) proj[(r0 + t) * LDP + C_UV + g * 128 + ft * 16 + fr] = f2bf(bf2f(uv[j][ft]) * (acc[ft][j] + bsv[j])); } }
}
__device__ void gmlp_sample_item(const Params& P, int layer, int sb, float* L) {
    const int tid = otid(), w = tid >> 6, lane = tid & 63; const size_t r0 = NPR + sb * 4;
    bf16_t* proj = (bf16_t*)(P.ws + WS_PROJ);
    float* Vn = L; float* MU = Vn + 4096; float* RS = MU + 4;
    __syncthreads();
    if (w < 4) { const bf16_t* vp = proj + (r0 + w) * LDP + C_UV + 1024 + lane * 16; const u32x4 a = *(const u32x4*)vp, c = *(const u32x4*)(vp + 8); float s = 0.f, sq = 0.f;
#pragma unroll
        for (int k = 0; k < 4; ++k) { float x0 = bflo(a[k]), x1 = bfhi(a[k]), x2 = bflo(c[k]), x3 = bfhi(c[k]); s += x0 + x1 + x2 + x3; sq += x0 * x0 + x1 * x1 + x2 * x2 + x3 * x3; }
        s = wave_sum(s); sq = wave_sum(sq);
        if (lane == 0) { const float mean = s * (1.f / 1024.f); const float var = fmaxf(sq * (1.f / 1024.f) - mean * mean, 0.f); MU[w] = mean; RS[w] = rsqrtf(var + EPSF); } }
    __syncthreads();
    for (int idx = tid; idx < 4096; idx += 512) { const int t = idx >> 10, c = idx & 1023;
        const float x = bf2f(proj[(r0 + t) * LDP + C_UV + 1024 + c]); const float vn = (x - MU[t]) * RS[t] * P.in[22][layer * 1024 + c] + P.in[23][layer * 1024 + c];
        Vn[idx] = vn; P.out[O_SGMV + ((size_t)((layer * 128 + sb) * 4 + t)) * 1024 + c] = vn; }
    __syncthreads();
    for (int idx = tid; idx < 4096; idx += 512) { const int t = idx >> 10, c = idx & 1023, g = c >> 7;
        const float* Wg = P.in[24] + ((size_t)(layer * 8 + g)) * 16384 + t * 128; float m = P.in[25][(layer * 8 + g) * 128 + t];
        for (int s = 0; s <= t; ++s) m += Wg[s] * Vn[s * 1024 + c];
        bf16_t* ap = proj + (r0 + t) * LDP + C_UV + c; *ap = f2bf(bf2f(*ap) * m); }
}

template <int R>
__device__ __forceinline__ void shortconv_rows(const Params& P, int layer, int r0, int tid) {
    bf16_t* proj = (bf16_t*)(P.ws + WS_PROJ);
    const float* cw = P.in[20] + layer * 3 * 1024;
    const int j = tid * 2; const int ss = seq_start(r0); const bool havePrev = (r0 - 2 >= ss);
    unsigned cg[R + 2], xs[R + 2], bg[R];
#pragma unroll
    for (int k = 0; k < R + 2; ++k) { cg[k] = 0u; xs[k] = 0u;
        if (k >= 2 || havePrev) { const bf16_t* rp = proj + (size_t)(r0 - 2 + k) * LDP + C_BCX + j; cg[k] = *(const unsigned*)(rp + 1024); xs[k] = *(const unsigned*)(rp + 2048); } }
#pragma unroll
    for (int k = 0; k < R; ++k) bg[k] = *(const unsigned*)(proj + (size_t)(r0 + k) * LDP + C_BCX + j);
    float pr0[R + 2], pr1[R + 2];
#pragma unroll
    for (int k = 0; k < R + 2; ++k) { pr0[k] = bflo(cg[k]) * bflo(xs[k]); pr1[k] = bfhi(cg[k]) * bfhi(xs[k]); }
    if (!havePrev && r0 >= NPR) { const float* st = P.in[6] + ((size_t)(layer * 128 + ((r0 - NPR) >> 2)) * 2) * 1024 + j; pr0[0] = st[0]; pr1[0] = st[1]; pr0[1] = st[1024]; pr1[1] = st[1025]; }
    const float w0a = cw[j], w0b = cw[j + 1], w1a = cw[1024 + j], w1b = cw[1025 + j], w2a = cw[2048 + j], w2b = cw[2049 + j];
#pragma unroll
    for (int k = 0; k < R; ++k) { const float y0 = w0a * pr0[k] + w1a * pr0[k + 1] + w2a * pr0[k + 2], y1 = w0b * pr1[k] + w1b * pr1[k + 1] + w2b * pr1[k + 2];
        *(unsigned*)(proj + (size_t)(r0 + k) * LDP + C_BCX + j) = pk2(bflo(bg[k]) * y0, bfhi(bg[k]) * y1);
        const int r = r0 + k;
        if (r < NPR) { const int l = r & 4095; if (l >= 4094) { float* o = P.out + O_PSCC + ((size_t)((layer * 4 + (r >> 12)) * 2 + (l - 4094))) * 1024 + j; o[0] = pr0[k + 2]; o[1] = pr1[k + 2]; } }
        else { const int l = (r - NPR) & 3; if (l >= 2) { float* o = P.out + O_SSCC + ((size_t)((layer * 128 + ((r - NPR) >> 2)) * 2 + (l - 2))) * 1024 + j; o[0] = pr0[k + 2]; o[1] = pr1[k + 2]; } }
    }
}
__device__ void shortconv_item(const Params& P, int layer, int item) {
    const int tid = otid();
    if (item < 1024) shortconv_rows<16>(P, layer, item * 16, tid); else shortconv_rows<4>(P, layer, NPR + (item - 1024) * 4, tid);
}
__device__ void ssdconv_state_item(const Params& P, int layer, int sq) {
    const bf16_t* proj = (const bf16_t*)(P.ws + WS_PROJ);
    const size_t rbase = sq < 4 ? (size_t)sq * 4096 + 4093 : (size_t)NPR + (size_t)(sq - 4) * 4 + 1;
    float* o = sq < 4 ? P.out + O_PSSDC + (size_t)(layer * 4 + sq) * 3 * 1536 : P.out + O_SSSDC + (size_t)(layer * 128 + (sq - 4)) * 3 * 1536;
    const int tid = otid(); bf16_t v[9];
#pragma unroll
    for (int i = 0; i < 9; ++i) { const int e = tid + i * 512, t = e / 1536, c = e - t * 1536; v[i] = proj[(rbase + t) * LDP + C_XBC + c]; }
#pragma unroll
    for (int i = 0; i < 9; ++i) o[tid + i * 512] = bf2f(v[i]);
}

template <int R>
__device__ __forceinline__ void ffn_act_unit(const Params& P, int layer, int r0, int oc) {
    const bf16_t* up = (const bf16_t*)(P.ws + WS_PROJ); bf16_t* act = (bf16_t*)(P.ws + WS_PROJ + UP_BYTES);
    const float* cw = P.in[30] + (size_t)layer * 3 * 5632; const float* cb = P.in[31] + (size_t)layer * 5632;
    const int j0 = oc * 8;
    float wa[3][8], wg[3][8], ba[8], bgv[8], pa[2][8], pg[2][8];
#pragma unroll
    for (int k = 0; k < 3; ++k) { const f32x4 a0 = *(const f32x4*)(cw + k * 5632 + j0), a1 = *(const f32x4*)(cw + k * 5632 + j0 + 4), g0 = *(const f32x4*)(cw + k * 5632 + 2816 + j0), g1 = *(const f32x4*)(cw + k * 5632 + 2816 + j0 + 4);
#pragma unroll
        for (int i = 0; i < 4; ++i) { wa[k][i] = a0[i]; wa[k][4 + i] = a1[i]; wg[k][i] = g0[i]; wg[k][4 + i] = g1[i]; } }
    { const f32x4 a0 = *(const f32x4*)(cb + j0), a1 = *(const f32x4*)(cb + j0 + 4), g0 = *(const f32x4*)(cb + 2816 + j0), g1 = *(const f32x4*)(cb + 2816 + j0 + 4);
#pragma unroll
      for (int i = 0; i < 4; ++i) { ba[i] = a0[i]; ba[4 + i] = a1[i]; bgv[i] = g0[i]; bgv[4 + i] = g1[i]; } }
    const int ss = seq_start(r0); const bool havePrev = (r0 - 2 >= ss);
#pragma unroll
    for (int k = 0; k < 2; ++k) {
        if (havePrev) { const u32x4 ua = *(const u32x4*)(up + (size_t)(r0 - 2 + k) * 5632 + j0), ug = *(const u32x4*)(up + (size_t)(r0 - 2 + k) * 5632 + 2816 + j0);
#pragma unroll
            for (int i = 0; i < 4; ++i) { pa[k][2 * i] = bflo(ua[i]); pa[k][2 * i + 1] = bfhi(ua[i]); pg[k][2 * i] = bflo(ug[i]); pg[k][2 * i + 1] = bfhi(ug[i]); } }
        else if (r0 >= NPR) { const float* pp = P.in[9] + ((size_t)(layer * 128 + ((r0 - NPR) >> 2)) * 2 + k) * 5632;
#pragma unroll
            for (int i = 0; i < 8; ++i) { pa[k][i] = pp[j0 + i]; pg[k][i] = pp[2816 + j0 + i]; } }
        else {
#pragma unroll
            for (int i = 0; i < 8; ++i) { pa[k][i] = 0.f; pg[k][i] = 0.f; } } }
#pragma unroll
    for (int kb = 0; kb < R; kb += 4) { u32x4 ua[4], ug[4];
#pragma unroll
        for (int q = 0; q < 4; ++q) { ua[q] = *(const u32x4*)(up + (size_t)(r0 + kb + q) * 5632 + j0); ug[q] = *(const u32x4*)(up + (size_t)(r0 + kb + q) * 5632 + 2816 + j0); }
#pragma unroll
        for (int q = 0; q < 4; ++q) { const int r = r0 + kb + q; float ca[8], cgv[8], o[8];
#pragma unroll
            for (int i = 0; i < 4; ++i) { ca[2 * i] = bflo(ua[q][i]); ca[2 * i + 1] = bfhi(ua[q][i]); cgv[2 * i] = bflo(ug[q][i]); cgv[2 * i + 1] = bfhi(ug[q][i]); }
#pragma unroll
            for (int i = 0; i < 8; ++i) { const float a = ba[i] + wa[0][i] * pa[0][i] + wa[1][i] * pa[1][i] + wa[2][i] * ca[i], g = bgv[i] + wg[0][i] * pg[0][i] + wg[1][i] * pg[1][i] + wg[2][i] * cgv[i];
                o[i] = silu_fast(a) * g; pa[0][i] = pa[1][i]; pa[1][i] = ca[i]; pg[0][i] = pg[1][i]; pg[1][i] = cgv[i]; }
            u32x4 ov; ov[0] = pk2(o[0], o[1]); ov[1] = pk2(o[2], o[3]); ov[2] = pk2(o[4], o[5]); ov[3] = pk2(o[6], o[7]);
            *(u32x4*)(act + (size_t)r * 2816 + j0) = ov;
            float* so = nullptr;
            if (r < NPR) { const int l = r & 4095; if (l >= 4094) so = P.out + O_PFFC + ((size_t)((layer * 4 + (r >> 12)) * 2 + (l - 4094))) * 5632; }
            else { const int l = (r - NPR) & 3; if (l >= 2) so = P.out + O_SFFC + ((size_t)((layer * 128 + ((r - NPR) >> 2)) * 2 + (l - 2))) * 5632; }
            if (so) {
#pragma unroll
                for (int i = 0; i < 8; ++i) { so[j0 + i] = ca[i]; so[2816 + j0 + i] = cgv[i]; } }
        } }
}
__device__ void phase_ffn_act(const Params& P, int layer) {
    constexpr int NU_P = 2048 * 352, NU_S = 128 * 352;
    for (int u = blockIdx.x * 512 + otid(); u < NU_P + NU_S; u += gridDim.x * 512) {
        if (u < NU_P) { const int rb = u / 352, oc = u - rb * 352; ffn_act_unit<8>(P, layer, rb * 8, oc); }
        else { const int v = u - NU_P, sq = v / 352, oc = v - sq * 352; ffn_act_unit<4>(P, layer, NPR + sq * 4, oc); }
    }
}

__device__ __forceinline__ void sgemm_partial(const bf16_t* A, int lda, const bf16_t* Bt, int ldb, int K, int row0, int col0, float* red, int tid) {
    const int w = tid >> 6, lane = tid & 63, fr = lane & 15, fq = lane >> 4;
    const int kw = K >> 3, k0 = w * kw;
    f32x4 acc[2][4];
#pragma unroll
    for (int mt = 0; mt < 2; ++mt)
#pragma unroll
        for (int nt = 0; nt < 4; ++nt) acc[mt][nt] = (f32x4){0.f, 0.f, 0.f, 0.f};
    const bf16_t* ap = A + (size_t)(row0 + fr) * lda + k0 + fq * 8;
    const bf16_t* bp = Bt + (size_t)(col0 + fr) * ldb + k0 + fq * 8;
    const int nks = kw >> 5;
#pragma unroll 4
    for (int ks = 0; ks < nks; ++ks) { bf16x8 a[2], b[4];
#pragma unroll
        for (int mt = 0; mt < 2; ++mt) a[mt] = *(const bf16x8*)(ap + (size_t)mt * 16 * lda + ks * 32);
#pragma unroll
        for (int nt = 0; nt < 4; ++nt) b[nt] = *(const bf16x8*)(bp + (size_t)nt * 16 * ldb + ks * 32);
#pragma unroll
        for (int mt = 0; mt < 2; ++mt)
#pragma unroll
            for (int nt = 0; nt < 4; ++nt) acc[mt][nt] = __builtin_amdgcn_mfma_f32_16x16x32_bf16(a[mt], b[nt], acc[mt][nt], 0, 0, 0); }
#pragma unroll
    for (int mt = 0; mt < 2; ++mt)
#pragma unroll
        for (int nt = 0; nt < 4; ++nt)
#pragma unroll
            for (int j = 0; j < 4; ++j) red[(w * 32 + mt * 16 + fq * 4 + j) * 64 + nt * 16 + fr] = acc[mt][nt][j];
}
__device__ __forceinline__ f32x4 sgemm_reduce(const float* red, int tid) {
    const int row = tid >> 4, c4 = (tid & 15) * 4; f32x4 sacc = (f32x4){0.f, 0.f, 0.f, 0.f};
#pragma unroll
    for (int w = 0; w < 8; ++w) sacc += *(const f32x4*)(red + (w * 32 + row) * 64 + c4);
    return sacc;
}
__device__ void sample_branch(const Params& P, int layer, float* red) {
    const int tid = otid(); const bf16_t* proj = (const bf16_t*)(P.ws + WS_PROJ); bf16_t* hbuf = (bf16_t*)(P.ws + WS_H);
    for (int piece = blockIdx.x; piece < 256; piece += gridDim.x) {
        const int row0 = (piece >> 4) * 32, col0 = (piece & 15) * 64; const size_t r = NPR + row0 + (tid >> 4); const int c = col0 + (tid & 15) * 4;
        f32x4 sum = (f32x4){0.f, 0.f, 0.f, 0.f};
        for (int z = 0; z < 4; ++z) {
            const int ao = z == 0 ? C_Z : (z == 1 ? C_BCX : (z == 2 ? C_Q : C_UV));
            __syncthreads();
            sgemm_partial(proj + (size_t)NPR * LDP + ao, LDP, (const bf16_t*)(P.ws + WS_WBR) + (size_t)(layer * 4 + z) * 1048576, 1024, 1024, row0, col0, red, tid);
            __syncthreads();
            const f32x4 v = sgemm_reduce(red, tid);
            const u32x2 gv = *(const u32x2*)(proj + r * LDP + C_GATE + z * 1024 + c);
            sum[0] += bflo(gv[0]) * v[0]; sum[1] += bfhi(gv[0]) * v[1]; sum[2] += bflo(gv[1]) * v[2]; sum[3] += bfhi(gv[1]) * v[3];
        }
        u32x2 o; o[0] = pk2(sum[0], sum[1]); o[1] = pk2(sum[2], sum[3]); *(u32x2*)(hbuf + r * 1024 + c) = o;
    }
}
__device__ void sample_resid(const Params& P, const bf16_t* A, int lda, const bf16_t* Bt, int K, const float* xin_s, float* xout, const float* ga, float* red) {
    const int tid = otid();
    for (int piece = blockIdx.x; piece < 256; piece += gridDim.x) {
        const int row0 = (piece >> 4) * 32, col0 = (piece & 15) * 64; const int rs = row0 + (tid >> 4), c = col0 + (tid & 15) * 4;
        __syncthreads();
        sgemm_partial(A, lda, Bt, K, K, row0, col0, red, tid);
        __syncthreads();
        const f32x4 v = sgemm_reduce(red, tid);
        const f32x4 xv = *(const f32x4*)(xin_s + (size_t)rs * 1024 + c), gv = *(const f32x4*)(ga + (size_t)(4 + (rs >> 2)) * 6144 + c);
        *(f32x4*)(xout + (size_t)(NPR + rs) * 1024 + c) = xv + gv * v;
    }
}

__device__ __forceinline__ void grid_bar(unsigned* ctr, unsigned& epoch) {
    asm volatile("s_waitcnt vmcnt(0) lgkmcnt(0)" ::: "memory");
    __syncthreads();
    epoch += 1;
    if (threadIdx.x == 0) {
        __builtin_amdgcn_fence(__ATOMIC_RELEASE, "agent");
        asm volatile("s_waitcnt vmcnt(0) lgkmcnt(0)" ::: "memory");
        __hip_atomic_fetch_add(ctr, 1u, __ATOMIC_RELAXED, __HIP_MEMORY_SCOPE_AGENT);
        const unsigned target = epoch * gridDim.x;
        while (__hip_atomic_load(ctr, __ATOMIC_RELAXED, __HIP_MEMORY_SCOPE_AGENT) < target) __builtin_amdgcn_s_sleep(1);
        __builtin_amdgcn_fence(__ATOMIC_ACQUIRE, "agent");
        asm volatile("s_waitcnt vmcnt(0) lgkmcnt(0)" ::: "memory");
    }
    __syncthreads();
}

#ifndef PHMASK
#define PHMASK 0xFFFFFFFF
#endif
#define EN(x) ((PHMASK >> (x)) & 1)
#ifndef DRYM
#define DRYM 0
#endif
#ifndef DBL
#define DBL 0
#endif
#define REP(x) (((DBL >> (x)) & 1) ? 2 : 1)
constexpr int PH_PER_LAYER = 11, N_PHASES = 2 + 4 * PH_PER_LAYER + 1;

__global__ void __launch_bounds__(512, 2) mega_fwd(Params P) {
    extern __shared__ __attribute__((aligned(16))) unsigned char lds_raw[];
    cg::grid_group grid = cg::this_grid();
    LAS unsigned char* ldsl = (LAS unsigned char*)lds_raw;
    bf16_t* proj = (bf16_t*)(P.ws + WS_PROJ);
    bf16_t* hbuf = (bf16_t*)(P.ws + WS_H);
    float* xbuf = P.out;
    float* mod = (float*)(P.ws + WS_MOD);
    unsigned* barctr = (unsigned*)(P.ws + WS_BAR); unsigned epoch = 0;
    for (int ph = P.ph_lo; ph < P.ph_hi; ++ph) {
        if (ph == 0) { for (int rp = 0; rp < REP(0); ++rp) phase_convert(P, (float*)lds_raw); }
        else if (ph == 1) {
            Gemm g{(const bf16_t*)(P.ws + WS_CACT), (const bf16_t*)(P.ws + WS_WADA), 1024, 1024, 1024, 1, 96, 0, 0, 0, 0, 0};
            EpiMod E{mod, P.in[11]};
            for (int rp = 0; rp < REP(1); ++rp) gemm_phase<EpiMod, 1>(ldsl, g, E);
        }
        else if (ph == N_PHASES - 1) { phase_final_norm(xbuf, P.in[33]); }
        else {
            const int layer = (ph - 2) / PH_PER_LAYER, sp = (ph - 2) % PH_PER_LAYER;
            const float* modL = mod + (size_t)layer * NCOND * 6144;
            const float* xin_p = layer == 0 ? P.in[0] : xbuf; const float* xin_s = layer == 0 ? P.in[1] : xbuf + (size_t)NPR * 1024;
            if (sp == 0) { for (int rp = 0; rp < REP(16); ++rp) phase_norm(xin_p, xin_s, P.in[12] + layer * 1024, modL, 0, 1024, hbuf); }
            else if (sp == 1) {
                Gemm g{hbuf, (const bf16_t*)(P.ws + WS_WIN) + (size_t)layer * 13568 * 1024, 1024, 1024, 1024, 66, 53, 0, 0, 0, 0, 0};
                EpiProj E{proj};
                for (int rp = 0; rp < REP(2); ++rp) gemm_phase<EpiProj, 1>(ldsl, g, E);
            }
            else if (sp == 2) {
                for (int it = blockIdx.x; it < 3972 + 256; it += gridDim.x) {
                    if (it < 512) { for (int rp = 0; rp < REP(3); ++rp) ssd_pass1_item(P, layer, it, lds_raw); }
                    else if (it < 1024) { for (int rp = (DRYM & 1) ? 0 : 1; rp < 2; ++rp) attn_prompt_item(P, layer, it - 512, lds_raw, rp == 0 && P.ph_lo == 0); }
                    else if (it < 1536) { for (int rp = (DRYM & 2) ? 0 : 1; rp < 2; ++rp) attn_sample_item(P, layer, it - 1024, (float*)lds_raw, rp == 0 && P.ph_lo == 0); }
                    else if (it < 2560) { for (int rp = (DRYM & 4) ? 0 : 1; rp < 2; ++rp) gmlp_prompt_item(P, layer, it - 1536, lds_raw, rp == 0 && P.ph_lo == 0); }
                    else if (it < 2688) { if (EN(8)) gmlp_sample_item(P, layer, it - 2560, (float*)lds_raw); }
                    else if (it < 3840) { if (EN(9)) shortconv_item(P, layer, it - 2688); }
                    else if (it < 3972) ssdconv_state_item(P, layer, it - 3840);
                    else ssd_item<2>(P, layer, it - 3972, (float*)lds_raw);
                }
            }
            else if (sp == 3) { phase_ssd_scan(P, layer); }
            else if (sp == 4) { for (int it = blockIdx.x; it < 512; it += gridDim.x) ssd_pass3_item(P, layer, it, lds_raw); }
            else if (sp == 5) {
                Gemm g{proj, (const bf16_t*)(P.ws + WS_WBR) + (size_t)layer * 4 * 1048576, LDP, 1024, 1024, 64, 4, C_Z, C_BCX, C_Q, C_UV, (size_t)1048576};
                EpiBranch E{proj, (float*)(P.ws + WS_MSUM), hbuf};
                for (int rp = 0; rp < REP(11); ++rp) gemm_phase<EpiBranch, 4>(ldsl, g, E);
                sample_branch(P, layer, (float*)lds_raw);
            }
            else if (sp == 6) {
                Gemm g{hbuf, (const bf16_t*)(P.ws + WS_WO) + (size_t)layer * 1048576, 1024, 1024, 1024, 64, 4, 0, 0, 0, 0, 0};
                EpiResid E{xin_p, xin_s, xbuf, modL + 2048};
                if (EN(12)) gemm_phase<EpiResid, 1>(ldsl, g, E);
                sample_resid(P, hbuf + (size_t)NPR * 1024, 1024, (const bf16_t*)(P.ws + WS_WO) + (size_t)layer * 1048576, 1024, xin_s, xbuf, modL + 2048, (float*)lds_raw);
            }
            else if (sp == 7) { for (int rp = 0; rp < REP(16); ++rp) phase_norm(xbuf, xbuf + (size_t)NPR * 1024, P.in[28] + layer * 1024, modL, 3072, 4096, hbuf); }
            else if (sp == 8) {
                Gemm g{hbuf, (const bf16_t*)(P.ws + WS_WUP) + (size_t)layer * 5632 * 1024, 1024, 1024, 1024, 66, 22, 0, 0, 0, 0, 0};
                EpiUp E{proj};
                for (int rp = 0; rp < REP(13); ++rp) gemm_phase<EpiUp, 1>(ldsl, g, E);
            }
            else if (sp == 9) { for (int rp = 0; rp < REP(14); ++rp) phase_ffn_act(P, layer); }
            else {
                Gemm g{(const bf16_t*)(P.ws + WS_PROJ + UP_BYTES), (const bf16_t*)(P.ws + WS_WDN) + (size_t)layer * 1024 * 2816, 2816, 2816, 2816, 64, 4, 0, 0, 0, 0, 0};
                EpiResid E{xbuf, xbuf + (size_t)NPR * 1024, xbuf, modL + 5120};
                if (EN(15)) gemm_phase<EpiResid, 1>(ldsl, g, E);
                sample_resid(P, (const bf16_t*)(P.ws + WS_PROJ + UP_BYTES) + (size_t)NPR * 2816, 2816, (const bf16_t*)(P.ws + WS_WDN) + (size_t)layer * 1024 * 2816, 2816, xbuf + (size_t)NPR * 1024, xbuf, modL + 5120, (float*)lds_raw);
            }
        }
        if (ph + 1 < P.ph_hi) { if (ph == 0) grid.sync(); else grid_bar(barctr, epoch); }
    }
}

extern "C" void kernel_launch(void* const* d_in, const int* in_sizes, int n_in, void* d_out, int out_size, void* d_ws, size_t ws_size, hipStream_t stream) {
    static int grid_blocks = 0;
    if (grid_blocks == 0) {
        if (n_in != 34 || (size_t)out_size != O_END || ws_size < WS_END + 256) { fprintf(stderr, "kernel_launch: unexpected sizes n_in %d out %d ws %zu (need %zu)\n", n_in, out_size, ws_size, (size_t)WS_END); grid_blocks = -1; return; }
        int dev = 0, cus = 0, per_cu = 0;
        (void)hipGetDevice(&dev); (void)hipDeviceGetAttribute(&cus, hipDeviceAttributeMultiprocessorCount, dev);
        if (hipFuncSetAttribute((const void*)mega_fwd, hipFuncAttributeMaxDynamicSharedMemorySize, LDS_BYTES) != hipSuccess) { fprintf(stderr, "hipFuncSetAttribute failed\n"); grid_blocks = -1; return; }
        if (hipOccupancyMaxActiveBlocksPerMultiprocessor(&per_cu, (const void*)mega_fwd, 512, LDS_BYTES) != hipSuccess || per_cu < 1) per_cu = 1;
        grid_blocks = cus * 1;
    }
    if (grid_blocks < 0) return;
    Params p{};
    for (int i = 0; i < 34; ++i) p.in[i] = (const float*)d_in[i];
    p.out = (float*)d_out; p.ws = (unsigned char*)d_ws; p.ph_lo = 0; p.ph_hi = N_PHASES;
    (void)hipMemsetAsync((unsigned char*)d_ws + WS_BAR, 0, 256, stream);
    void* args[] = {&p};
    hipError_t e = hipLaunchCooperativeKernel((const void*)mega_fwd, dim3(grid_blocks), dim3(512), args, LDS_BYTES, stream);
    if (e != hipSuccess) fprintf(stderr, "cooperative launch failed: %s (grid %d)\n", hipGetErrorString(e), grid_blocks);
}
```

Before: 7.802 ms.

## Batch epilogue loads, use bpermute shuffles, force-inline phases, add dry-run hooks

The bias and gate vectors are hoisted out of the row loops in the modulation and residual epilogues. The branch epilogue now issues all gate and partial-sum loads before doing the arithmetic, so more memory requests are in flight at once. Wave shuffles are rewritten as explicit ds_bpermute, every phase function is force-inlined, and the workspace and output pointers are pinned to scalar registers for each phase. New dry-run and repeat hooks are added for shortconv, ssd pass3 and sample_branch; these grow code size and register pressure in the single cooperative megakernel.

```diff
diff --git a/kernel.hip b/kernel.hip
--- a/kernel.hip
+++ b/kernel.hip
@@ -47,9 +47,10 @@
 __device__ __forceinline__ float bfhi(unsigned v) { return __uint_as_float(v & 0xffff0000u); }
 __device__ __forceinline__ unsigned pk2(float lo, float hi) { unsigned r; asm("v_cvt_pk_bf16_f32 %0, %1, %2" : "=v"(r) : "v"(lo), "v"(hi)); return r; }
 __device__ __forceinline__ bf16_t f2bf(float f) { return (bf16_t)(pk2(f, 0.f) & 0xffffu); }
-__device__ __forceinline__ float wave_sum(float v) {
-#pragma unroll
-    for (int o = 32; o > 0; o >>= 1) v += __shfl_xor(v, o);
+__device__ __forceinline__ float shx(float v, int o, int lane) { return __int_as_float(__builtin_amdgcn_ds_bpermute((lane ^ o) << 2, __float_as_int(v))); }
+__device__ __forceinline__ float wave_sum(float v, int lane) {
+#pragma unroll
+    for (int o = 32; o > 0; o >>= 1) v += shx(v, o, lane);
     return v;
 }
 __device__ __forceinline__ int otid() { int t = threadIdx.x; asm volatile("" : "+v"(t)); return t; }
@@ -182,6 +183,11 @@
     static constexpr bool PERM = false;
     float* mod; const float* bada;
     __device__ __forceinline__ void operator()(const f32x4 (&acc)[2][2][4][2], const Unit& u, int wr, int wc, int fr, int fq) const {
+        f32x4 bv[2][2];
+#pragma unroll
+        for (int bj = 0; bj < 2; ++bj)
+#pragma unroll
+            for (int n = 0; n < 2; ++n) bv[bj][n] = *(const f32x4*)(bada + u.pn * BM + bj * HALF + wc * 32 + n * 16 + fq * 4);
 #pragma unroll
         for (int ai = 0; ai < 2; ++ai)
 #pragma unroll
@@ -190,7 +196,7 @@
                 for (int bj = 0; bj < 2; ++bj)
 #pragma unroll
                     for (int n = 0; n < 2; ++n) { const int c = u.pn * BM + bj * HALF + wc * 32 + n * 16 + fq * 4; const int layer = c / 6144, cc = c - layer * 6144;
-                        const f32x4 b = *(const f32x4*)(bada + c); *(f32x4*)(mod + ((size_t)(layer * NCOND + r)) * 6144 + cc) = acc[ai][bj][m][n] + b; } }
+                        *(f32x4*)(mod + ((size_t)(layer * NCOND + r)) * 6144 + cc) = acc[ai][bj][m][n] + bv[bj][n]; } }
     }
 };
 struct EpiProj {
@@ -233,37 +239,48 @@
 #pragma unroll
         for (int bj = 0; bj < 2; ++bj) { const int c = u.pn * BM + bj * HALF + wc * 32 + fq * 8;
 #pragma unroll
-            for (int ai = 0; ai < 2; ++ai)
+            for (int ai = 0; ai < 2; ++ai) {
+                u32x4 gt[4]; f32x4 s0[4], s1[4];
 #pragma unroll
                 for (int m = 0; m < 4; ++m) { const int r = u.pm * BM + ai * HALF + wr * 64 + m * 16 + fr;
-                    const u32x4 gv = *(const u32x4*)(proj + (size_t)r * LDP + C_GATE + z * 1024 + c);
-                    float* mp = msum + (size_t)r * 1024 + c;
-                    f32x4 s0 = (f32x4){0.f, 0.f, 0.f, 0.f}, s1 = s0;
-                    if (z > 0) { s0 = *(const f32x4*)mp; s1 = *(const f32x4*)(mp + 4); }
-                    const f32x4 a = acc[ai][bj][m][0], b = acc[ai][bj][m][1];
-                    s0[0] += bflo(gv[0]) * a[0]; s0[1] += bfhi(gv[0]) * a[1]; s0[2] += bflo(gv[1]) * a[2]; s0[3] += bfhi(gv[1]) * a[3];
-                    s1[0] += bflo(gv[2]) * b[0]; s1[1] += bfhi(gv[2]) * b[1]; s1[2] += bflo(gv[3]) * b[2]; s1[3] += bfhi(gv[3]) * b[3];
-                    if (z < 3) { *(f32x4*)mp = s0; *(f32x4*)(mp + 4) = s1; }
-                    else { u32x4 o; o[0] = pk2(s0[0], s0[1]); o[1] = pk2(s0[2], s0[3]); o[2] = pk2(s1[0], s1[1]); o[3] = pk2(s1[2], s1[3]);
-                        *(u32x4*)(merged + (size_t)r * 1024 + c) = o; } } }
+                    gt[m] = *(const u32x4*)(proj + (size_t)r * LDP + C_GATE + z * 1024 + c);
+                    s0[m] = (f32x4){0.f, 0.f, 0.f, 0.f}; s1[m] = s0[m];
+                    if (z > 0) { const float* mp = msum + (size_t)r * 1024 + c; s0[m] = *(const f32x4*)mp; s1[m] = *(const f32x4*)(mp + 4); } }
+#pragma unroll
+                for (int m = 0; m < 4; ++m) { const int r = u.pm * BM + ai * HALF + wr * 64 + m * 16 + fr; float* mp = msum + (size_t)r * 1024 + c;
+                    const f32x4 a = acc[ai][bj][m][0], b = acc[ai][bj][m][1]; const u32x4 gv = gt[m]; f32x4 t0 = s0[m], t1 = s1[m];
+                    t0[0] += bflo(gv[0]) * a[0]; t0[1] += bfhi(gv[0]) * a[1]; t0[2] += bflo(gv[1]) * a[2]; t0[3] += bfhi(gv[1]) * a[3];
+                    t1[0] += bflo(gv[2]) * b[0]; t1[1] += bfhi(gv[2]) * b[1]; t1[2] += bflo(gv[3]) * b[2]; t1[3] += bfhi(gv[3]) * b[3];
+                    if (z < 3) { *(f32x4*)mp = t0; *(f32x4*)(mp + 4) = t1; }
+                    else { u32x4 o; o[0] = pk2(t0[0], t0[1]); o[1] = pk2(t0[2], t0[3]); o[2] = pk2(t1[0], t1[1]); o[3] = pk2(t1[2], t1[3]);
+                        *(u32x4*)(merged + (size_t)r * 1024 + c) = o; } } } }
     }
 };
 struct EpiResid {
     static constexpr bool PERM = false;
     const float* xin_p; const float* xin_s; float* xout; const float* ga;
     __device__ __forceinline__ void operator()(const f32x4 (&acc)[2][2][4][2], const Unit& u, int wr, int wc, int fr, int fq) const {
-#pragma unroll
-        for (int ai = 0; ai < 2; ++ai)
-#pragma unroll
-            for (int m = 0; m < 4; ++m) { const int r = u.pm * BM + ai * HALF + wr * 64 + m * 16 + fr;
-                const float* xr = r < NPR ? xin_p + (size_t)r * 1024 : xin_s + (size_t)(r - NPR) * 1024;
-                const float* gr = ga + (size_t)cond_row(r) * 6144;
+        const float* gr = ga + (size_t)(u.pm >> 4) * 6144;
+        f32x4 gv[2][2];
+#pragma unroll
+        for (int bj = 0; bj < 2; ++bj)
+#pragma unroll
+            for (int n = 0; n < 2; ++n) gv[bj][n] = *(const f32x4*)(gr + u.pn * BM + bj * HALF + wc * 32 + n * 16 + fq * 4);
+#pragma unroll
+        for (int am = 0; am < 4; ++am) { const int ai = am >> 1, m0 = (am & 1) * 2;
+            f32x4 xv[2][2][2];
+#pragma unroll
+            for (int mm = 0; mm < 2; ++mm) { const int r = u.pm * BM + ai * HALF + wr * 64 + (m0 + mm) * 16 + fr;
 #pragma unroll
                 for (int bj = 0; bj < 2; ++bj)
 #pragma unroll
-                    for (int n = 0; n < 2; ++n) { const int c = u.pn * BM + bj * HALF + wc * 32 + n * 16 + fq * 4;
-                        const f32x4 xv = *(const f32x4*)(xr + c), gv = *(const f32x4*)(gr + c);
-                        *(f32x4*)(xout + (size_t)r * 1024 + c) = xv + gv * acc[ai][bj][m][n]; } }
+                    for (int n = 0; n < 2; ++n) xv[mm][bj][n] = *(const f32x4*)(xin_p + (size_t)r * 1024 + u.pn * BM + bj * HALF + wc * 32 + n * 16 + fq * 4); }
+#pragma unroll
+            for (int mm = 0; mm < 2; ++mm) { const int r = u.pm * BM + ai * HALF + wr * 64 + (m0 + mm) * 16 + fr;
+#pragma unroll
+                for (int bj = 0; bj < 2; ++bj)
+#pragma unroll
+                    for (int n = 0; n < 2; ++n) *(f32x4*)(xout + (size_t)r * 1024 + u.pn * BM + bj * HALF + wc * 32 + n * 16 + fq * 4) = xv[mm][bj][n] + gv[bj][n] * acc[ai][bj][m0 + mm][n]; } }
     }
 };
 
@@ -283,7 +300,7 @@
     r -= T_DN;
     c.src = P.in[10] + (size_t)layer * 1024 * 6144; c.dst = (bf16_t*)(P.ws + WS_WADA) + (size_t)layer * 6144 * 1024; c.K = 1024; c.N = 6144; c.k0 = (r / 96) * 64; c.n0 = (r % 96) * 64; return c;
 }
-__device__ void phase_convert(const Params& P, float* T) {
+__device__ __forceinline__ void phase_convert(const Params& P, float* T) {
     constexpr int NT = 4 * 8320;
     const int tid = otid();
     int t = blockIdx.x;
@@ -316,7 +333,7 @@
     }
 }
 
-__device__ void phase_norm(const float* xp, const float* xs, const float* g, const float* modL, int shofs, int scofs, bf16_t* hout) {
+__device__ __forceinline__ void phase_norm(const float* xp, const float* xs, const float* g, const float* modL, int shofs, int scofs, bf16_t* hout) {
     const int tid = otid(); const int w = tid >> 6, lane = tid & 63;
     for (int r = blockIdx.x * 8 + w; r < NTOK; r += gridDim.x * 8) {
         const float* x = r < NPR ? xp + (size_t)r * 1024 : xs + (size_t)(r - NPR) * 1024;
@@ -324,7 +341,7 @@
         f32x4 v[4]; float ss = 0.f;
 #pragma unroll
         for (int i = 0; i < 4; ++i) { v[i] = *(const f32x4*)(x + i * 256 + lane * 4); ss += v[i][0] * v[i][0] + v[i][1] * v[i][1] + v[i][2] * v[i][2] + v[i][3] * v[i][3]; }
-        ss = wave_sum(ss); const float rs = rsqrtf(ss * (1.f / 1024.f) + EPSF);
+        ss = wave_sum(ss, lane); const float rs = rsqrtf(ss * (1.f / 1024.f) + EPSF);
 #pragma unroll
         for (int i = 0; i < 4; ++i) { const int c = i * 256 + lane * 4;
             const f32x4 gv = *(const f32x4*)(g + c), sc = *(const f32x4*)(mr + scofs + c), sh = *(const f32x4*)(mr + shofs + c);
@@ -333,20 +350,20 @@
             *(u32x2*)(hout + (size_t)r * 1024 + c) = pk; }
     }
 }
-__device__ void phase_final_norm(float* x, const float* g) {
+__device__ __forceinline__ void phase_final_norm(float* x, const float* g) {
     const int tid = otid(); const int w = tid >> 6, lane = tid & 63;
     for (int r = blockIdx.x * 8 + w; r < NTOK; r += gridDim.x * 8) {
         float* xr = x + (size_t)r * 1024; f32x4 v[4]; float ss = 0.f;
 #pragma unroll
         for (int i = 0; i < 4; ++i) { v[i] = *(const f32x4*)(xr + i * 256 + lane * 4); ss += v[i][0] * v[i][0] + v[i][1] * v[i][1] + v[i][2] * v[i][2] + v[i][3] * v[i][3]; }
-        ss = wave_sum(ss); const float rs = rsqrtf(ss * (1.f / 1024.f) + EPSF);
+        ss = wave_sum(ss, lane); const float rs = rsqrtf(ss * (1.f / 1024.f) + EPSF);
 #pragma unroll
         for (int i = 0; i < 4; ++i) { const int c = i * 256 + lane * 4; const f32x4 gv = *(const f32x4*)(g + c); *(f32x4*)(xr + c) = v[i] * rs * gv; }
     }
 }
 
 template <int MODE>
-__device__ void ssd_item(const Params& P, int layer, int item, float* L) {
+__device__ __forceinline__ void ssd_item(const Params& P, int layer, int item, float* L) {
     const int tid = otid(), w = tid >> 6, lane = tid & 63;
     bf16_t* proj = (bf16_t*)(P.ws + WS_PROJ);
     float* states = (float*)(P.ws + WS_SSDST); float* decs = (float*)(P.ws + WS_SSDDEC);
@@ -401,7 +418,7 @@
 #pragma unroll
                 for (int n4 = 0; n4 < 16; ++n4) { const f32x4 cv = C4[n4]; y0 += h[n4 * 4] * cv[0] + h[n4 * 4 + 2] * cv[2]; y1 += h[n4 * 4 + 1] * cv[1] + h[n4 * 4 + 3] * cv[3]; }
                 float y = y0 + y1 + Dh * xv; y *= siluf_(ZS[t * 512 + w * 64 + lane]);
-                const float sq = wave_sum(y * y); if (lane == 0) SSQ[(s0 + t) * 8 + w] = sq;
+                const float sq = wave_sum(y * y, lane); if (lane == 0) SSQ[(s0 + t) * 8 + w] = sq;
                 proj[(size_t)(r0 + s0 + t) * LDP + C_Z + hd * 64 + lane] = f2bf(y);
             }
         }
@@ -436,7 +453,7 @@
     __syncthreads();
     if (tid < 256) { const int hh = tid >> 6, l = tid & 63; const float a0 = ACS[hh * 128 + 2 * l], a1 = ACS[hh * 128 + 2 * l + 1]; float sum = a0 + a1;
 #pragma unroll
-        for (int o = 1; o < 64; o <<= 1) { const float v = __shfl_up(sum, o); if (l >= o) sum += v; }
+        for (int o = 1; o < 64; o <<= 1) { const float v = __int_as_float(__builtin_amdgcn_ds_bpermute(((l - o) & 63) << 2, __float_as_int(sum))); if (l >= o) sum += v; }
         ACS[hh * 128 + 2 * l] = sum - a1; ACS[hh * 128 + 2 * l + 1] = sum; }
     __syncthreads();
 }
@@ -490,7 +507,7 @@
         }
     }
 }
-__device__ void ssd_pass1_item(const Params& P, int layer, int item, unsigned char* lds) {
+__device__ __forceinline__ void ssd_pass1_item(const Params& P, int layer, int item, unsigned char* lds) {
     const int tid = otid(), w = __builtin_amdgcn_readfirstlane(tid >> 6), lane = tid & 63, fr = lane & 15, fq = lane >> 4;
     const int b = item >> 7, c = (item >> 2) & 31, g = item & 3; const size_t r0 = (size_t)b * 4096 + (size_t)c * 128;
     const bf16_t* proj = (const bf16_t*)(P.ws + WS_PROJ);
@@ -523,7 +540,7 @@
             for (int j = 0; j < 4; ++j) sp[((pb + pi) * 16 + fq * 4 + j) * 64 + nt * 16 + fr] = acc[pi][nt][j];
     if (tid < 4) decs[(b * 32 + c) * 16 + g * 4 + tid] = __expf(ACS[tid * 128 + 127]);
 }
-__device__ void ssd_pass3_item(const Params& P, int layer, int item, unsigned char* lds) {
+__device__ __forceinline__ void ssd_pass3_item(const Params& P, int layer, int item, unsigned char* lds, bool dry = false) {
     const int tid = otid(), w = __builtin_amdgcn_readfirstlane(tid >> 6), lane = tid & 63, fr = lane & 15, fq = lane >> 4;
     const int b = item >> 7, c = (item >> 2) & 31, g = item & 3; const size_t r0 = (size_t)b * 4096 + (size_t)c * 128;
     bf16_t* proj = (bf16_t*)(P.ws + WS_PROJ);
@@ -583,14 +600,14 @@
 #pragma unroll
             for (int pt = 0; pt < 4; ++pt) { const int p = pt * 16 + fr; const float x = bf2f(XT4[xt_idx(hh * 64 + p, t)]) * idt;
                 bf16_t* zp = zrow[j] + hh * 64 + pt * 16;
-                float y = yd[pt][j] + et * yo[pt][j] + Dh * x; y *= silu_fast(bf2f(zv[j][pt])); ssq[j] += y * y; *zp = f2bf(y); } }
+                float y = yd[pt][j] + et * yo[pt][j] + Dh * x; y *= silu_fast(bf2f(zv[j][pt])); ssq[j] += y * y; if (!dry) *zp = f2bf(y); } }
     }
     asm volatile("s_waitcnt vmcnt(0)" ::: "memory");
     const float* ng = P.in[19] + layer * 1024 + g * 256 + fr;
 #pragma unroll
     for (int j = 0; j < 4; ++j) { float v = ssq[j];
 #pragma unroll
-        for (int o = 8; o > 0; o >>= 1) v += __shfl_xor(v, o);
+        for (int o = 8; o > 0; o >>= 1) v += shx(v, o, lane);
         ssq[j] = rsqrtf(v * (1.f / 256.f) + EPSF); }
     for (int hb = 0; hb < 16; hb += 4) { bf16_t yv[4][4]; float gv[4];
 #pragma unroll
@@ -600,9 +617,9 @@
 #pragma unroll
         for (int q = 0; q < 4; ++q)
 #pragma unroll
-            for (int j = 0; j < 4; ++j) *(zrow[j] + (hb + q) * 16) = f2bf(bf2f(yv[q][j]) * ssq[j] * gv[q]); }
-}
-__device__ void phase_ssd_scan(const Params& P, int layer) {
+            for (int j = 0; j < 4; ++j) { if (!dry) *(zrow[j] + (hb + q) * 16) = f2bf(bf2f(yv[q][j]) * ssq[j] * gv[q]); } }
+}
+__device__ __forceinline__ void phase_ssd_scan(const Params& P, int layer) {
     float* states = (float*)(P.ws + WS_SSDST); const float* decs = (const float*)(P.ws + WS_SSDDEC);
     for (int e = blockIdx.x * 512 + otid(); e < 4 * 16 * 4096; e += gridDim.x * 512) {
         const int b = e >> 16, hd = (e >> 12) & 15, pn = e & 4095; float carry = 0.f;
@@ -615,7 +632,7 @@
     }
 }
 
-__device__ void attn_prompt_item(const Params& P, int layer, int item, unsigned char* lds, bool dry = false) {
+__device__ __forceinline__ void attn_prompt_item(const Params& P, int layer, int item, unsigned char* lds, bool dry = false) {
     const int tid = otid(), w = tid >> 6, lane = tid & 63, fr = lane & 15, fq = lane >> 4;
     const int b = item >> 7, nb = (item >> 2) & 31, kvh = item & 3;
     bf16_t* proj = (bf16_t*)(P.ws + WS_PROJ);
@@ -665,12 +682,12 @@
 #pragma unroll
         for (int j = 0; j < 4; ++j) { float m = mx[j];
 #pragma unroll
-            for (int o = 8; o > 0; o >>= 1) m = fmaxf(m, __shfl_xor(m, o));
+            for (int o = 8; o > 0; o >>= 1) m = fmaxf(m, shx(m, o, lane));
             m = fmaxf(m, sink); float sum = 0.f;
 #pragma unroll
             for (int nt = 0; nt < 9; ++nt) { const float p = __expf(S[nt][j] - m); S[nt][j] = p; sum += p; }
 #pragma unroll
-            for (int o = 8; o > 0; o >>= 1) sum += __shfl_xor(sum, o);
+            for (int o = 8; o > 0; o >>= 1) sum += shx(sum, o, lane);
             inv[j] = 1.f / (sum + __expf(sink - m)); }
 #pragma unroll
         for (int nt = 0; nt < 9; ++nt)
@@ -697,7 +714,7 @@
             P.out[O_PK + o] = bf2f(proj[row * LDP + C_K + kvh * 64 + d]); P.out[O_PV + o] = bf2f(proj[row * LDP + C_V + kvh * 64 + d]); }
     }
 }
-__device__ void attn_sample_item(const Params& P, int layer, int item, float* L, bool dry = false) {
+__device__ __forceinline__ void attn_sample_item(const Params& P, int layer, int item, float* L, bool dry = false) {
     const int tid = otid(), w = tid >> 6, lane = tid & 63;
     const int sb = item >> 2, kvh = item & 3, r0 = NPR + sb * 4;
     bf16_t* proj = (bf16_t*)(P.ws + WS_PROJ);
@@ -729,10 +746,10 @@
         float v0 = Sc[qr * 136 + lane], v1 = Sc[qr * 136 + 64 + lane], v2 = lane < 4 ? Sc[qr * 136 + 128 + lane] : -INFINITY;
         float m = fmaxf(fmaxf(v0, v1), v2);
 #pragma unroll
-        for (int o = 32; o > 0; o >>= 1) m = fmaxf(m, __shfl_xor(m, o));
+        for (int o = 32; o > 0; o >>= 1) m = fmaxf(m, shx(m, o, lane));
         m = fmaxf(m, sink);
         v0 = __expf(v0 - m); v1 = __expf(v1 - m); v2 = __expf(v2 - m);
-        const float sum = wave_sum(v0 + v1 + v2); const float inv = 1.f / (sum + __expf(sink - m));
+        const float sum = wave_sum(v0 + v1 + v2, lane); const float inv = 1.f / (sum + __expf(sink - m));
         Sc[qr * 136 + lane] = v0 * inv; Sc[qr * 136 + 64 + lane] = v1 * inv; if (lane < 4) Sc[qr * 136 + 128 + lane] = v2 * inv; }
     __syncthreads();
     for (int idx = tid; idx < 1024; idx += 512) { const int qr = idx >> 6, d = idx & 63; float o = 0.f;
@@ -740,7 +757,7 @@
         if (!dry) proj[(size_t)(r0 + (qr >> 2)) * LDP + C_Q + (kvh * 4 + (qr & 3)) * 64 + d] = f2bf(o); }
 }
 
-__device__ void gmlp_prompt_item(const Params& P, int layer, int item, unsigned char* lds, bool dry = false) {
+__device__ __forceinline__ void gmlp_prompt_item(const Params& P, int layer, int item, unsigned char* lds, bool dry = false) {
     const int tid = otid(), w = tid >> 6, lane = tid & 63, fr = lane & 15, fq = lane >> 4;
     const int b = item >> 8, chn = (item >> 3) & 31, g = item & 7;
     const size_t r0 = (size_t)b * 4096 + (size_t)chn * 128;
@@ -755,7 +772,7 @@
         for (int i = 0; i < 8; ++i) { const int t = w * 16 + hb * 8 + i; float s = 0.f, sq = 0.f;
 #pragma unroll
             for (int k = 0; k < 4; ++k) { float x0 = bflo(av[i][k]), x1 = bfhi(av[i][k]), x2 = bflo(cv8[i][k]), x3 = bfhi(cv8[i][k]); s += x0 + x1 + x2 + x3; sq += x0 * x0 + x1 * x1 + x2 * x2 + x3 * x3; }
-            s = wave_sum(s); sq = wave_sum(sq);
+            s = wave_sum(s, lane); sq = wave_sum(sq, lane);
             if (lane == 0) { const float mean = s * (1.f / 1024.f); const float var = fmaxf(sq * (1.f / 1024.f) - mean * mean, 0.f); MU[t] = mean; RS[t] = rsqrtf(var + EPSF); } } }
     const float* Wg = P.in[24] + ((size_t)(layer * 8 + g)) * 16384;
 #pragma unroll
@@ -787,7 +804,7 @@
 #pragma unroll
         for (int ft = 0; ft < 8; ++ft) { if (!dry) proj[(r0 + t) * LDP + C_UV + g * 128 + ft * 16 + fr] = f2bf(bf2f(uv[j][ft]) * (acc[ft][j] + bsv[j])); } }
 }
-__device__ void gmlp_sample_item(const Params& P, int layer, int sb, float* L) {
+__device__ __forceinline__ void gmlp_sample_item(const Params& P, int layer, int sb, float* L) {
     const int tid = otid(), w = tid >> 6, lane = tid & 63; const size_t r0 = NPR + sb * 4;
     bf16_t* proj = (bf16_t*)(P.ws + WS_PROJ);
     float* Vn = L; float* MU = Vn + 4096; float* RS = MU + 4;
@@ -795,7 +812,7 @@
     if (w < 4) { const bf16_t* vp = proj + (r0 + w) * LDP + C_UV + 1024 + lane * 16; const u32x4 a = *(const u32x4*)vp, c = *(const u32x4*)(vp + 8); float s = 0.f, sq = 0.f;
 #pragma unroll
         for (int k = 0; k < 4; ++k) { float x0 = bflo(a[k]), x1 = bfhi(a[k]), x2 = bflo(c[k]), x3 = bfhi(c[k]); s += x0 + x1 + x2 + x3; sq += x0 * x0 + x1 * x1 + x2 * x2 + x3 * x3; }
-        s = wave_sum(s); sq = wave_sum(sq);
+        s = wave_sum(s, lane); sq = wave_sum(sq, lane);
         if (lane == 0) { const float mean = s * (1.f / 1024.f); const float var = fmaxf(sq * (1.f / 1024.f) - mean * mean, 0.f); MU[w] = mean; RS[w] = rsqrtf(var + EPSF); } }
     __syncthreads();
     for (int idx = tid; idx < 4096; idx += 512) { const int t = idx >> 10, c = idx & 1023;
@@ -809,7 +826,7 @@
 }
 
 template <int R>
-__device__ __forceinline__ void shortconv_rows(const Params& P, int layer, int r0, int tid) {
+__device__ __forceinline__ void shortconv_rows(const Params& P, int layer, int r0, int tid, bool dry) {
     bf16_t* proj = (bf16_t*)(P.ws + WS_PROJ);
     const float* cw = P.in[20] + layer * 3 * 1024;
     const int j = tid * 2; const int ss = seq_start(r0); const bool havePrev = (r0 - 2 >= ss);
@@ -826,17 +843,17 @@
     const float w0a = cw[j], w0b = cw[j + 1], w1a = cw[1024 + j], w1b = cw[1025 + j], w2a = cw[2048 + j], w2b = cw[2049 + j];
 #pragma unroll
     for (int k = 0; k < R; ++k) { const float y0 = w0a * pr0[k] + w1a * pr0[k + 1] + w2a * pr0[k + 2], y1 = w0b * pr1[k] + w1b * pr1[k + 1] + w2b * pr1[k + 2];
-        *(unsigned*)(proj + (size_t)(r0 + k) * LDP + C_BCX + j) = pk2(bflo(bg[k]) * y0, bfhi(bg[k]) * y1);
+        if (!dry) *(unsigned*)(proj + (size_t)(r0 + k) * LDP + C_BCX + j) = pk2(bflo(bg[k]) * y0, bfhi(bg[k]) * y1);
         const int r = r0 + k;
         if (r < NPR) { const int l = r & 4095; if (l >= 4094) { float* o = P.out + O_PSCC + ((size_t)((layer * 4 + (r >> 12)) * 2 + (l - 4094))) * 1024 + j; o[0] = pr0[k + 2]; o[1] = pr1[k + 2]; } }
         else { const int l = (r - NPR) & 3; if (l >= 2) { float* o = P.out + O_SSCC + ((size_t)((layer * 128 + ((r - NPR) >> 2)) * 2 + (l - 2))) * 1024 + j; o[0] = pr0[k + 2]; o[1] = pr1[k + 2]; } }
     }
 }
-__device__ void shortconv_item(const Params& P, int layer, int item) {
+__device__ __forceinline__ void shortconv_item(const Params& P, int layer, int item, bool dry = false) {
     const int tid = otid();
-    if (item < 1024) shortconv_rows<16>(P, layer, item * 16, tid); else shortconv_rows<4>(P, layer, NPR + (item - 1024) * 4, tid);
-}
-__device__ void ssdconv_state_item(const Params& P, int layer, int sq) {
+    if (item < 1024) shortconv_rows<16>(P, layer, item * 16, tid, dry); else shortconv_rows<4>(P, layer, NPR + (item - 1024) * 4, tid, dry);
+}
+__device__ __forceinline__ void ssdconv_state_item(const Params& P, int layer, int sq) {
     const bf16_t* proj = (const bf16_t*)(P.ws + WS_PROJ);
     const size_t rbase = sq < 4 ? (size_t)sq * 4096 + 4093 : (size_t)NPR + (size_t)(sq - 4) * 4 + 1;
     float* o = sq < 4 ? P.out + O_PSSDC + (size_t)(layer * 4 + sq) * 3 * 1536 : P.out + O_SSSDC + (size_t)(layer * 128 + (sq - 4)) * 3 * 1536;
@@ -893,7 +910,7 @@
                 for (int i = 0; i < 8; ++i) { so[j0 + i] = ca[i]; so[2816 + j0 + i] = cgv[i]; } }
         } }
 }
-__device__ void phase_ffn_act(const Params& P, int layer) {
+__device__ __forceinline__ void phase_ffn_act(const Params& P, int layer) {
     constexpr int NU_P = 2048 * 352, NU_S = 128 * 352;
     for (int u = blockIdx.x * 512 + otid(); u < NU_P + NU_S; u += gridDim.x * 512) {
         if (u < NU_P) { const int rb = u / 352, oc = u - rb * 352; ffn_act_unit<8>(P, layer, rb * 8, oc); }
@@ -935,7 +952,7 @@
     for (int w = 0; w < 8; ++w) sacc += *(const f32x4*)(red + (w * 32 + row) * 64 + c4);
     return sacc;
 }
-__device__ void sample_branch(const Params& P, int layer, float* red) {
+__device__ __forceinline__ void sample_branch(const Params& P, int layer, float* red) {
     const int tid = otid(); const bf16_t* proj = (const bf16_t*)(P.ws + WS_PROJ); bf16_t* hbuf = (bf16_t*)(P.ws + WS_H);
     for (int piece = blockIdx.x; piece < 256; piece += gridDim.x) {
         const int row0 = (piece >> 4) * 32, col0 = (piece & 15) * 64; const size_t r = NPR + row0 + (tid >> 4); const int c = col0 + (tid & 15) * 4;
@@ -952,7 +969,7 @@
         u32x2 o; o[0] = pk2(sum[0], sum[1]); o[1] = pk2(sum[2], sum[3]); *(u32x2*)(hbuf + r * 1024 + c) = o;
     }
 }
-__device__ void sample_resid(const Params& P, const bf16_t* A, int lda, const bf16_t* Bt, int K, const float* xin_s, float* xout, const float* ga, float* red) {
+__device__ __forceinline__ void sample_resid(const Params& P, const bf16_t* A, int lda, const bf16_t* Bt, int K, const float* xin_s, float* xout, const float* ga, float* red) {
     const int tid = otid();
     for (int piece = blockIdx.x; piece < 256; piece += gridDim.x) {
         const int row0 = (piece >> 4) * 32, col0 = (piece & 15) * 64; const int rs = row0 + (tid >> 4), c = col0 + (tid & 15) * 4;
@@ -969,7 +986,7 @@
     asm volatile("s_waitcnt vmcnt(0) lgkmcnt(0)" ::: "memory");
     __syncthreads();
     epoch += 1;
-    if (threadIdx.x == 0) {
+    if (otid() == 0) {
         __builtin_amdgcn_fence(__ATOMIC_RELEASE, "agent");
         asm volatile("s_waitcnt vmcnt(0) lgkmcnt(0)" ::: "memory");
         __hip_atomic_fetch_add(ctr, 1u, __ATOMIC_RELAXED, __HIP_MEMORY_SCOPE_AGENT);
@@ -994,16 +1011,19 @@
 #define REP(x) (((DBL >> (x)) & 1) ? 2 : 1)
 constexpr int PH_PER_LAYER = 11, N_PHASES = 2 + 4 * PH_PER_LAYER + 1;
 
-__global__ void __launch_bounds__(512, 2) mega_fwd(Params P) {
+__global__ void __launch_bounds__(512, 2) mega_fwd(Params PK) {
     extern __shared__ __attribute__((aligned(16))) unsigned char lds_raw[];
     cg::grid_group grid = cg::this_grid();
     LAS unsigned char* ldsl = (LAS unsigned char*)lds_raw;
-    bf16_t* proj = (bf16_t*)(P.ws + WS_PROJ);
-    bf16_t* hbuf = (bf16_t*)(P.ws + WS_H);
-    float* xbuf = P.out;
-    float* mod = (float*)(P.ws + WS_MOD);
-    unsigned* barctr = (unsigned*)(P.ws + WS_BAR); unsigned epoch = 0;
-    for (int ph = P.ph_lo; ph < P.ph_hi; ++ph) {
+    unsigned epoch = 0;
+    for (int ph = PK.ph_lo; ph < PK.ph_hi; ++ph) {
+        Params P = PK;
+        { unsigned char* w_ = P.ws; asm volatile("" : "+s"(w_)); P.ws = w_; float* o_ = P.out; asm volatile("" : "+s"(o_)); P.out = o_; }
+        unsigned* barctr = (unsigned*)(P.ws + WS_BAR);
+        bf16_t* proj = (bf16_t*)(P.ws + WS_PROJ);
+        bf16_t* hbuf = (bf16_t*)(P.ws + WS_H);
+        float* xbuf = P.out;
+        float* mod = (float*)(P.ws + WS_MOD);
         if (ph == 0) { for (int rp = 0; rp < REP(0); ++rp) phase_convert(P, (float*)lds_raw); }
         else if (ph == 1) {
             Gemm g{(const bf16_t*)(P.ws + WS_CACT), (const bf16_t*)(P.ws + WS_WADA), 1024, 1024, 1024, 1, 96, 0, 0, 0, 0, 0};
@@ -1028,18 +1048,18 @@
                     else if (it < 1536) { for (int rp = (DRYM & 2) ? 0 : 1; rp < 2; ++rp) attn_sample_item(P, layer, it - 1024, (float*)lds_raw, rp == 0 && P.ph_lo == 0); }
                     else if (it < 2560) { for (int rp = (DRYM & 4) ? 0 : 1; rp < 2; ++rp) gmlp_prompt_item(P, layer, it - 1536, lds_raw, rp == 0 && P.ph_lo == 0); }
                     else if (it < 2688) { if (EN(8)) gmlp_sample_item(P, layer, it - 2560, (float*)lds_raw); }
-                    else if (it < 3840) { if (EN(9)) shortconv_item(P, layer, it - 2688); }
+                    else if (it < 3840) { for (int rp = (DRYM & 8) ? 0 : 1; rp < 2; ++rp) shortconv_item(P, layer, it - 2688, rp == 0 && P.ph_lo == 0); }
                     else if (it < 3972) ssdconv_state_item(P, layer, it - 3840);
                     else ssd_item<2>(P, layer, it - 3972, (float*)lds_raw);
                 }
             }
             else if (sp == 3) { phase_ssd_scan(P, layer); }
-            else if (sp == 4) { for (int it = blockIdx.x; it < 512; it += gridDim.x) ssd_pass3_item(P, layer, it, lds_raw); }
+            else if (sp == 4) { for (int it = blockIdx.x; it < 512; it += gridDim.x) for (int rp = (DRYM & 16) ? 0 : 1; rp < 2; ++rp) ssd_pass3_item(P, layer, it, lds_raw, rp == 0 && P.ph_lo == 0); }
             else if (sp == 5) {
                 Gemm g{proj, (const bf16_t*)(P.ws + WS_WBR) + (size_t)layer * 4 * 1048576, LDP, 1024, 1024, 64, 4, C_Z, C_BCX, C_Q, C_UV, (size_t)1048576};
                 EpiBranch E{proj, (float*)(P.ws + WS_MSUM), hbuf};
                 for (int rp = 0; rp < REP(11); ++rp) gemm_phase<EpiBranch, 4>(ldsl, g, E);
-                sample_branch(P, layer, (float*)lds_raw);
+                for (int rp = 0; rp < REP(17); ++rp) sample_branch(P, layer, (float*)lds_raw);
             }
             else if (sp == 6) {
                 Gemm g{hbuf, (const bf16_t*)(P.ws + WS_WO) + (size_t)layer * 1048576, 1024, 1024, 1024, 64, 4, 0, 0, 0, 0, 0};
```

Result: no change. 7.714 ms (-1.1%).
